# Performance work log

Hardware: AMD Instinct MI355X
Metric: run time of the kernel (lower is better)

## Reference

```python
"""Hybrid decoder layer: macaron SwiGLU pair around a gated parallel token-mixing block.

One layer computes
  x <- x + 1/2 * SwiGLU_1(RMSNorm(x))
  h  = RMSNorm(x)
  one combined projection h @ w_in -> [stick-breaking q,k,v | dilated q,k,v | memory-attn q | 3 branch gates]
  A: stick-breaking attention (6 heads, strictly causal, no softmax, no positions)
  B: LongNet dilated sliding-window softmax attention (3 groups x 2 heads with (w,d) = (128,1),(512,4),(2048,16)),
     QK-norm + shared T5 relative bias; the groups are combined per position by their softmax denominators
  C: cross-attention into 256 memory tokens (4 heads, QK-norm)
  each branch -> D_MODEL, merged by per-channel sigmoid gates from h, then one output projection
  x <- x + merged @ w_out
  x <- x + 1/2 * SwiGLU_2(RMSNorm(x))
Inputs: x (BATCH, SEQ, D_MODEL), mem (BATCH, 256, D_MODEL), weights. Output: (BATCH, SEQ, D_MODEL).
"""
import math
import jax
import jax.numpy as jnp
from jax import lax
import numpy as np

D_MODEL = 1024
BATCH = 4
SEQ = 8192
DEPTH = 1

HEAD_DIM = 64
N_SB_HEADS = 6
DIL_GROUPS = ((128, 1), (512, 4), (2048, 16))
HG = 2
N_DIL_HEADS = HG * len(DIL_GROUPS)
N_X_HEADS = 4
N_MEM = 256
D_FF = 2816
N_BUCKETS = 32
MAX_DISTANCE = 2048
Q_BLOCK = 128
EPS = 1e-6
N_BRANCH = 3
SB_W = N_SB_HEADS * HEAD_DIM
DIL_W = N_DIL_HEADS * HEAD_DIM
DIL_OUT_W = HG * HEAD_DIM
X_W = N_X_HEADS * HEAD_DIM
IN_COLS = 3 * SB_W + 3 * DIL_W + X_W + N_BRANCH * D_MODEL


def _rmsnorm(x, g):
    xf = x.astype(jnp.float32)
    y = xf * lax.rsqrt(jnp.mean(xf * xf, axis=-1, keepdims=True) + EPS)
    return (y * g.astype(jnp.float32)).astype(x.dtype)


def _swiglu(h, w_gu, w_down):
    a, b = jnp.split(h @ w_gu, 2, axis=-1)
    return (jax.nn.silu(a) * b) @ w_down


def _t5_bucket(dist):
    max_exact = N_BUCKETS // 2
    nf = jnp.maximum(dist, 1).astype(jnp.float32)
    large = max_exact + (jnp.log(nf / max_exact) / math.log(MAX_DISTANCE / max_exact)
                         * (N_BUCKETS - max_exact)).astype(jnp.int32)
    large = jnp.minimum(large, N_BUCKETS - 1)
    return jnp.where(dist < max_exact, dist, large)


def _stick_breaking(q, k, v):
    B, S, H, Dh = q.shape
    scale = 1.0 / math.sqrt(Dh)
    s_pos = jnp.arange(S, dtype=jnp.int32)

    def block(t0):
        qb = lax.dynamic_slice_in_dim(q, t0, Q_BLOCK, axis=1)
        z = jnp.einsum('bqhd,bkhd->bhqk', qb, k).astype(jnp.float32) * scale
        t = t0 + jnp.arange(Q_BLOCK, dtype=jnp.int32)
        causal = (s_pos[None, :] < t[:, None])[None, None]
        log_beta = jax.nn.log_sigmoid(z)
        log_keep = jnp.where(causal, jax.nn.log_sigmoid(-z), 0.0)
        after = lax.cumsum(log_keep, axis=3, reverse=True) - log_keep
        a = jnp.where(causal, jnp.exp(log_beta + after), 0.0)
        return jnp.einsum('bhqk,bkhd->bqhd', a.astype(v.dtype), v)

    starts = jnp.arange(S // Q_BLOCK, dtype=jnp.int32) * Q_BLOCK
    o = lax.map(block, starts)
    return o.transpose(1, 0, 2, 3, 4).reshape(B, S, H * Dh)


def _dilated_attention(q, k, v, rel_bias):
    B, S, _, Dh = q.shape
    qs = [q[:, :, g * HG:(g + 1) * HG] for g in range(len(DIL_GROUPS))]
    ks = [k[:, :, g * HG:(g + 1) * HG] for g in range(len(DIL_GROUPS))]
    vs = [v[:, :, g * HG:(g + 1) * HG] for g in range(len(DIL_GROUPS))]
    dists, biases = [], []
    for g, (w, d) in enumerate(DIL_GROUPS):
        dist = d * jnp.arange(w // d + 1, dtype=jnp.int32)
        dists.append(dist)
        tbl = rel_bias[:, g * HG:(g + 1) * HG].astype(jnp.float32)
        biases.append(tbl[_t5_bucket(dist)].T)

    def block(t0):
        t = t0 + jnp.arange(Q_BLOCK, dtype=jnp.int32)
        outs, lses = [], []
        for g in range(len(DIL_GROUPS)):
            qb = lax.dynamic_slice_in_dim(qs[g], t0, Q_BLOCK, axis=1)
            idx = t[:, None] - dists[g][None, :]
            valid = idx >= 0
            idx = jnp.maximum(idx, 0)
            kg = ks[g][:, idx]
            vg = vs[g][:, idx]
            logits = jnp.einsum('bqhd,bqkhd->bhqk', qb, kg).astype(jnp.float32)
            logits = logits + biases[g][None, :, None, :]
            logits = jnp.where(valid[None, None], logits, -jnp.inf)
            lse = jax.nn.logsumexp(logits, axis=-1)
            p = jnp.exp(logits - lse[..., None])
            outs.append(jnp.einsum('bhqk,bqkhd->bqhd', p.astype(vg.dtype), vg).astype(jnp.float32))
            lses.append(lse)
        wts = jax.nn.softmax(jnp.stack(lses, axis=0), axis=0)
        wts = wts.transpose(0, 1, 3, 2)[..., None]
        o = jnp.sum(wts * jnp.stack(outs, axis=0), axis=0)
        return o.astype(q.dtype).reshape(B, Q_BLOCK, HG * Dh)

    starts = jnp.arange(S // Q_BLOCK, dtype=jnp.int32) * Q_BLOCK
    o = lax.map(block, starts)
    return o.transpose(1, 0, 2, 3).reshape(B, S, HG * Dh)


def _memory_attention(q, mk, mv):
    B, S, H, Dh = q.shape
    logits = jnp.einsum('bshd,bmhd->bhsm', q, mk).astype(jnp.float32)
    p = jax.nn.softmax(logits, axis=-1)
    o = jnp.einsum('bhsm,bmhd->bshd', p.astype(mv.dtype), mv)
    return o.reshape(B, S, H * Dh)


def setup_inputs(seed: int = 0) -> dict:
    key = jax.random.key(seed)
    ks = jax.random.split(key, 24)
    f32 = jnp.float32

    def w(k, shape, fan_in, mult=1.0):
        return jax.random.normal(k, shape, f32) * (mult * fan_in ** -0.5)

    def gain(k, shape):
        return 1.0 + 0.05 * jax.random.normal(k, shape, f32)

    return {
        "x": jax.random.normal(ks[0], (BATCH, SEQ, D_MODEL), f32),
        "mem": jax.random.normal(ks[1], (BATCH, N_MEM, D_MODEL), f32),
        "rel_bias": 0.2 * jax.random.normal(ks[2], (N_BUCKETS, N_DIL_HEADS), f32),
        "ffn1_norm": gain(ks[3], (DEPTH, D_MODEL)),
        "ffn1_w_gu": w(ks[4], (DEPTH, D_MODEL, 2 * D_FF), D_MODEL),
        "ffn1_w_down": w(ks[5], (DEPTH, D_FF, D_MODEL), D_FF),
        "mix_norm": gain(ks[6], (DEPTH, D_MODEL)),
        "mem_norm": gain(ks[7], (DEPTH, D_MODEL)),
        "w_in": w(ks[8], (DEPTH, D_MODEL, IN_COLS), D_MODEL),
        "w_mem_kv": w(ks[9], (DEPTH, D_MODEL, 2 * X_W), D_MODEL),
        "dil_q_gain": gain(ks[10], (DEPTH, HEAD_DIM)),
        "dil_k_gain": gain(ks[11], (DEPTH, HEAD_DIM)),
        "x_q_gain": gain(ks[12], (DEPTH, HEAD_DIM)),
        "x_k_gain": gain(ks[13], (DEPTH, HEAD_DIM)),
        "w_br_sb": w(ks[14], (DEPTH, SB_W, D_MODEL), SB_W),
        "w_br_dil": w(ks[15], (DEPTH, DIL_OUT_W, D_MODEL), DIL_OUT_W),
        "w_br_x": w(ks[16], (DEPTH, X_W, D_MODEL), X_W),
        "w_out": w(ks[17], (DEPTH, D_MODEL, D_MODEL), D_MODEL),
        "ffn2_norm": gain(ks[18], (DEPTH, D_MODEL)),
        "ffn2_w_gu": w(ks[19], (DEPTH, D_MODEL, 2 * D_FF), D_MODEL),
        "ffn2_w_down": w(ks[20], (DEPTH, D_FF, D_MODEL), D_FF),
    }


def reference(x, mem, rel_bias, ffn1_norm, ffn1_w_gu, ffn1_w_down, mix_norm, mem_norm, w_in,
              w_mem_kv, dil_q_gain, dil_k_gain, x_q_gain, x_k_gain, w_br_sb, w_br_dil, w_br_x,
              w_out, ffn2_norm, ffn2_w_gu, ffn2_w_down):
    B, S, D = x.shape
    M = mem.shape[1]
    scale = 1.0 / math.sqrt(HEAD_DIM)
    split_at = [int(i) for i in np.cumsum([SB_W, SB_W, SB_W, DIL_W, DIL_W, DIL_W, X_W])]
    for l in range(DEPTH):
        x = x + 0.5 * _swiglu(_rmsnorm(x, ffn1_norm[l]), ffn1_w_gu[l], ffn1_w_down[l])

        h = _rmsnorm(x, mix_norm[l])
        proj = h @ w_in[l]
        q_sb, k_sb, v_sb, q_d, k_d, v_d, q_x, gates = jnp.split(proj, split_at, axis=-1)

        o_sb = _stick_breaking(q_sb.reshape(B, S, N_SB_HEADS, HEAD_DIM),
                               k_sb.reshape(B, S, N_SB_HEADS, HEAD_DIM),
                               v_sb.reshape(B, S, N_SB_HEADS, HEAD_DIM))

        qd = _rmsnorm(q_d.reshape(B, S, N_DIL_HEADS, HEAD_DIM), dil_q_gain[l]) * scale
        kd = _rmsnorm(k_d.reshape(B, S, N_DIL_HEADS, HEAD_DIM), dil_k_gain[l])
        o_dil = _dilated_attention(qd, kd, v_d.reshape(B, S, N_DIL_HEADS, HEAD_DIM), rel_bias)

        mn = _rmsnorm(mem, mem_norm[l])
        mk, mv = jnp.split(mn @ w_mem_kv[l], 2, axis=-1)
        mk = _rmsnorm(mk.reshape(B, M, N_X_HEADS, HEAD_DIM), x_k_gain[l])
        mv = mv.reshape(B, M, N_X_HEADS, HEAD_DIM)
        qx = _rmsnorm(q_x.reshape(B, S, N_X_HEADS, HEAD_DIM), x_q_gain[l]) * scale
        o_x = _memory_attention(qx, mk, mv)

        g = jax.nn.sigmoid(gates.astype(jnp.float32)).reshape(B, S, N_BRANCH, D).astype(x.dtype)
        merged = (g[:, :, 0] * (o_sb @ w_br_sb[l])
                  + g[:, :, 1] * (o_dil @ w_br_dil[l])
                  + g[:, :, 2] * (o_x @ w_br_x[l]))
        x = x + merged @ w_out[l]

        x = x + 0.5 * _swiglu(_rmsnorm(x, ffn2_norm[l]), ffn2_w_gu[l], ffn2_w_down[l])
    return x
```

## Files before the change

kernel.hip:

```cpp
#include <hip/hip_runtime.h>
#include <cstdint>
#include <cstdio>

constexpr int NB = 4, S = 8192, D = 1024, M = NB * S;
constexpr int FF = 2816, NGU = 2 * FF;
constexpr int HD = 64;
constexpr int NQKV = 2560, NGATE = 3072, INCOLS = NQKV + NGATE;
constexpr int NMEM = 256, MROWS = NB * NMEM;
constexpr int NOC = 768;
constexpr float EPS = 1e-6f;
constexpr float LOG2E = 1.4426950408889634f;
constexpr float QSCALE = 0.125f * LOG2E;

typedef unsigned short bf16_t;
__device__ __forceinline__ float bf2f(bf16_t v) { return __uint_as_float(((unsigned)v) << 16); }
__device__ __forceinline__ bf16_t f2bf(float f) { unsigned u = __float_as_uint(f); return (bf16_t)((u + 0x7fffu + ((u >> 16) & 1u)) >> 16); }

constexpr size_t MiB = 1u << 20;
constexpr size_t WS_CTL = 0, CTL_ZERO_BYTES = 1 * MiB;
constexpr size_t WS_SS1 = 256 * 1024, WS_SS2 = 384 * 1024, WS_RSTD0 = 512 * 1024, WS_BIAS = 768 * 1024;
constexpr size_t WS_WGU1 = 2 * MiB, WS_WD1 = 13 * MiB, WS_WIN = 19 * MiB, WS_WGU2 = 30 * MiB, WS_WD2 = 41 * MiB, WS_WOUT = 47 * MiB, WS_WSB = 49 * MiB, WS_WDIL = 50 * MiB, WS_WX = 51 * MiB;
constexpr size_t WS_MK = 54 * MiB, WS_MVT = 55 * MiB;
constexpr size_t WS_XB = 64 * MiB;
constexpr size_t WS_BIG = 128 * MiB;
constexpr size_t WS_G = 288 * MiB;
constexpr size_t WS_END = 480 * MiB;
static_assert(WS_WGU1 + (size_t)NGU * D * 2 <= WS_WD1 && WS_WD1 + (size_t)D * FF * 2 <= WS_WIN && WS_WIN + (size_t)INCOLS * D * 2 <= WS_WGU2 && WS_WGU2 + (size_t)NGU * D * 2 <= WS_WD2 &&
              WS_WD2 + (size_t)D * FF * 2 <= WS_WOUT && WS_WOUT + (size_t)D * D * 2 <= WS_WSB && WS_XB + (size_t)M * D * 2 <= WS_BIG && WS_BIG + (size_t)M * NQKV * 2 <= WS_G && WS_G + (size_t)M * NGATE * 2 <= WS_END, "d_ws map");

__device__ const unsigned char T5B[3][129] = {
 {0,1,2,3,4,5,6,7,8,9,10,11,12,13,14,15,16,16,16,16,16,16,17,17,17,17,17,17,17,17,18,18,18,18,18,18,18,18,18,18,19,19,19,19,19,19,19,19,19,19,19,19,19,19,20,20,20,20,20,20,20,20,20,20,20,20,20,20,20,20,20,20,20,21,21,21,21,21,21,21,21,21,21,21,21,21,21,21,21,21,21,21,21,21,21,21,21,21,21,22,22,22,22,22,22,22,22,22,22,22,22,22,22,22,22,22,22,22,22,22,22,22,22,22,22,22,22,22,22},
 {0,4,8,12,16,16,17,17,18,18,19,19,19,19,20,20,20,20,20,21,21,21,21,21,21,22,22,22,22,22,22,22,22,22,23,23,23,23,23,23,23,23,23,23,23,23,24,24,24,24,24,24,24,24,24,24,24,24,24,24,24,24,25,25,25,25,25,25,25,25,25,25,25,25,25,25,25,25,25,25,25,25,25,26,26,26,26,26,26,26,26,26,26,26,26,26,26,26,26,26,26,26,26,26,26,26,26,26,26,26,26,26,26,27,27,27,27,27,27,27,27,27,27,27,27,27,27,27,27},
 {0,16,18,19,20,21,21,22,22,23,23,23,24,24,24,24,25,25,25,25,25,26,26,26,26,26,26,26,26,27,27,27,27,27,27,27,27,27,27,28,28,28,28,28,28,28,28,28,28,28,28,28,29,29,29,29,29,29,29,29,29,29,29,29,29,29,29,29,29,29,30,30,30,30,30,30,30,30,30,30,30,30,30,30,30,30,30,30,30,30,30,30,30,30,30,31,31,31,31,31,31,31,31,31,31,31,31,31,31,31,31,31,31,31,31,31,31,31,31,31,31,31,31,31,31,31,31,31,31}};

struct Ptrs {
    const float *x, *mem, *rel_bias, *ffn1_norm, *ffn1_w_gu, *ffn1_w_down, *mix_norm, *mem_norm, *w_in, *w_mem_kv,
                *dil_q_gain, *dil_k_gain, *x_q_gain, *x_k_gain, *w_br_sb, *w_br_dil, *w_br_x, *w_out, *ffn2_norm, *ffn2_w_gu, *ffn2_w_down;
    float* out; unsigned char* ws;
};

namespace nv {
__global__ void __launch_bounds__(256) rowprep(const float* x, bf16_t* XB, float* RSTD) {
    const int row = blockIdx.x * 4 + (threadIdx.x >> 6), lane = threadIdx.x & 63;
    const float* xr = x + (size_t)row * D; float s = 0.f;
    for (int c = lane; c < D; c += 64) { const float v = xr[c]; s += v * v; XB[(size_t)row * D + c] = f2bf(v); }
    for (int o = 1; o < 64; o <<= 1) s += __shfl_xor(s, o);
    if (lane == 0) RSTD[row] = 1.0f / sqrtf(s * (1.0f / D) + EPS);
}
__global__ void bias_tab(const float* rel_bias, float* BIAS) {
    const int i = threadIdx.x; if (i >= 129) return;
    for (int g = 0; g < 3; ++g) for (int hh = 0; hh < 2; ++hh) BIAS[(g * 2 + hh) * 129 + i] = rel_bias[T5B[g][i] * 6 + g * 2 + hh] * LOG2E;
}
__device__ __forceinline__ void tile_mm(float (&acc)[4][4], const bf16_t* A, int lda, const float* W, int ldw, int wcol, const float* gain, int K, int row0, float* sA, float* sB) {
    const int tid = threadIdx.x, ty = tid >> 4, tx = tid & 15;
    for (int k0 = 0; k0 < K; k0 += 16) {
        { const int r = tid >> 2, kk = (tid & 3) * 4; const bf16_t* ap = A + (size_t)(row0 + r) * lda + k0 + kk;
          for (int i = 0; i < 4; ++i) sA[(kk + i) * 65 + r] = bf2f(ap[i]); }
        { const int k = tid >> 4, n = (tid & 15) * 4; const float g = gain ? gain[k0 + k] : 1.0f; const float* wp = W + (size_t)(k0 + k) * ldw + wcol + n;
          for (int j = 0; j < 4; ++j) sB[k * 64 + n + j] = wp[j] * g; }
        __syncthreads();
#pragma unroll
        for (int k = 0; k < 16; ++k) { float a[4], b[4];
#pragma unroll
            for (int i = 0; i < 4; ++i) a[i] = sA[k * 65 + ty * 4 + i];
#pragma unroll
            for (int j = 0; j < 4; ++j) b[j] = sB[k * 64 + tx * 4 + j];
#pragma unroll
            for (int i = 0; i < 4; ++i)
#pragma unroll
                for (int j = 0; j < 4; ++j) acc[i][j] += a[i] * b[j]; }
        __syncthreads();
    }
}
#define NV_TILE_DECL __shared__ float sA[16 * 65]; __shared__ float sB[16 * 64]; const int tid = threadIdx.x, ty = tid >> 4, tx = tid & 15; const int row0 = blockIdx.y * 64, col0 = blockIdx.x * 64;
#define NV_ZERO(a) for (int i = 0; i < 4; ++i) for (int j = 0; j < 4; ++j) a[i][j] = 0.f;

__global__ void __launch_bounds__(256) ffn_up(const bf16_t* A, const float* W, const float* gain, const float* RSTD, const float* SS, bf16_t* H) {
    NV_TILE_DECL; float a[4][4], b[4][4]; NV_ZERO(a); NV_ZERO(b);
    tile_mm(a, A, D, W, NGU, col0, gain, D, row0, sA, sB);
    tile_mm(b, A, D, W, NGU, FF + col0, gain, D, row0, sA, sB);
    for (int i = 0; i < 4; ++i) { const int row = row0 + ty * 4 + i; const float r = RSTD ? RSTD[row] : 1.0f / sqrtf(SS[row] * (1.0f / D) + EPS);
        for (int j = 0; j < 4; ++j) { const float av = a[i][j] * r, bv = b[i][j] * r; const float h = av / (1.0f + __expf(-av)) * bv; H[(size_t)row * FF + col0 + tx * 4 + j] = f2bf(h); } }
}
__global__ void __launch_bounds__(256) gemm_res(const bf16_t* A, int lda, int K, const float* W, const float* res, float alpha, float* out, bf16_t* XB, float* SS) {
    NV_TILE_DECL; float a[4][4]; NV_ZERO(a);
    tile_mm(a, A, lda, W, D, col0, nullptr, K, row0, sA, sB);
    for (int i = 0; i < 4; ++i) { const int row = row0 + ty * 4 + i; float s = 0.f;
        for (int j = 0; j < 4; ++j) { const size_t o = (size_t)row * D + col0 + tx * 4 + j; const float v = res[o] + alpha * a[i][j]; out[o] = v; if (XB) XB[o] = f2bf(v); s += v * v; }
        if (SS) { s += __shfl_xor(s, 1); s += __shfl_xor(s, 2); s += __shfl_xor(s, 4); s += __shfl_xor(s, 8); if (tx == 0) atomicAdd(SS + row, s); } }
}
__global__ void __launch_bounds__(256) win(const bf16_t* A, const float* W, const float* gain, const float* SS, const float* gq, const float* gk, const float* gxq, bf16_t* QKV, bf16_t* G) {
    NV_TILE_DECL; float a[4][4]; NV_ZERO(a);
    tile_mm(a, A, D, W, INCOLS, col0, gain, D, row0, sA, sB);
    const int head = col0 / 64;
    for (int i = 0; i < 4; ++i) { const int row = row0 + ty * 4 + i; const float r = 1.0f / sqrtf(SS[row] * (1.0f / D) + EPS); float s = 0.f;
        for (int j = 0; j < 4; ++j) { a[i][j] *= r; s += a[i][j] * a[i][j]; }
        s += __shfl_xor(s, 1); s += __shfl_xor(s, 2); s += __shfl_xor(s, 4); s += __shfl_xor(s, 8);
        const float hr = 1.0f / sqrtf(s * (1.0f / HD) + EPS);
        for (int j = 0; j < 4; ++j) { const int d = tx * 4 + j; float v = a[i][j];
            if (head >= 40) { G[(size_t)row * NGATE + (col0 - NQKV) + d] = f2bf(1.0f / (1.0f + __expf(-v))); continue; }
            if (head < 6) v *= QSCALE;
            else if (head >= 18 && head < 24) v = v * hr * gq[d] * QSCALE;
            else if (head >= 24 && head < 30) v = v * hr * gk[d];
            else if (head >= 36) v = v * hr * gxq[d] * QSCALE;
            QKV[(size_t)row * NQKV + col0 + d] = f2bf(v); } }
}
__global__ void __launch_bounds__(512) memkv(const float* mem, const float* gmem, const float* W, const float* gxk, bf16_t* MK, bf16_t* MVT) {
    __shared__ float sx[D]; __shared__ float red[8];
    const int row = blockIdx.x, tid = threadIdx.x, lane = tid & 63, w = tid >> 6; float s = 0.f;
    for (int c = tid; c < D; c += 512) { const float v = mem[(size_t)row * D + c]; s += v * v; sx[c] = v * gmem[c]; }
    for (int o = 1; o < 64; o <<= 1) s += __shfl_xor(s, o);
    if (lane == 0) red[w] = s; __syncthreads();
    float tot = 0.f; for (int i = 0; i < 8; ++i) tot += red[i];
    const float r = 1.0f / sqrtf(tot * (1.0f / D) + EPS);
    float acc = 0.f; for (int k = 0; k < D; ++k) acc += sx[k] * W[(size_t)k * 512 + tid];
    acc *= r;
    const int b = row / NMEM, m = row % NMEM, head = w & 3, d = lane;
    if (w < 4) { float q = acc * acc; for (int o = 1; o < 64; o <<= 1) q += __shfl_xor(q, o);
        MK[(size_t)row * 256 + head * 64 + d] = f2bf(acc / sqrtf(q * (1.0f / HD) + EPS) * gxk[d]); }
    else MVT[((size_t)(b * 4 + head) * 64 + d) * NMEM + m] = f2bf(acc);
}
__device__ __forceinline__ void load_row64(float (&v)[64], const bf16_t* p) {
    const uint4* p4 = (const uint4*)p;
#pragma unroll
    for (int i = 0; i < 8; ++i) { const uint4 u = p4[i]; const unsigned w[4] = {u.x, u.y, u.z, u.w};
#pragma unroll
        for (int j = 0; j < 4; ++j) { v[i * 8 + j * 2] = __uint_as_float(w[j] << 16); v[i * 8 + j * 2 + 1] = __uint_as_float(w[j] & 0xffff0000u); } }
}
__global__ void __launch_bounds__(64) sb_attn(const bf16_t* QKV, bf16_t* OC) {
    const int t = blockIdx.x * 64 + threadIdx.x, h = blockIdx.y, b = blockIdx.z;
    float q[64], o[64]; load_row64(q, QKV + (size_t)(b * S + t) * NQKV + h * 64);
#pragma unroll
    for (int d = 0; d < 64; ++d) o[d] = 0.f;
    float after = 0.f;
    for (int s = blockIdx.x * 64 + 62; s >= 0; --s) {
        const bf16_t* kp = QKV + (size_t)(b * S + s) * NQKV + 384 + h * 64; const bf16_t* vp = kp + 384;
        float kv[64]; load_row64(kv, kp); float z = 0.f;
#pragma unroll
        for (int d = 0; d < 64; ++d) z += q[d] * kv[d];
        const float e = exp2f(-fabsf(z)), l2 = log2f(1.0f + e), sp = fmaxf(z, 0.f) + l2, lb = z - sp;
        const bool on = s < t; const float a = on ? exp2f(lb + after) : 0.f; if (on) after -= sp;
        load_row64(kv, vp);
#pragma unroll
        for (int d = 0; d < 64; ++d) o[d] += a * kv[d];
    }
    bf16_t* op = OC + (size_t)(b * S + t) * NOC + h * 64;
#pragma unroll
    for (int d = 0; d < 64; ++d) op[d] = f2bf(o[d]);
}
__global__ void __launch_bounds__(64) dil_attn(const bf16_t* QKV, const float* BIAS, bf16_t* OC) {
    const int t = blockIdx.x * 64 + threadIdx.x, hh = blockIdx.y, b = blockIdx.z;
    float o[64];
#pragma unroll
    for (int d = 0; d < 64; ++d) o[d] = 0.f;
    float mx = -1e30f, Z = 0.f;
    for (int g = 0; g < 3; ++g) { const int dl = g == 0 ? 1 : (g == 1 ? 4 : 16); const int head = g * 2 + hh;
        float q[64]; load_row64(q, QKV + (size_t)(b * S + t) * NQKV + 1152 + head * 64);
        for (int i = 0; i <= 128; ++i) { const int pos = t - dl * i; if (pos < 0) break;
            const bf16_t* kp = QKV + (size_t)(b * S + pos) * NQKV + 1536 + head * 64; float kv[64]; load_row64(kv, kp); float z = 0.f;
#pragma unroll
            for (int d = 0; d < 64; ++d) z += q[d] * kv[d];
            z += BIAS[(g * 2 + hh) * 129 + i];
            const float mn = fmaxf(mx, z), al = exp2f(mx - mn), p = exp2f(z - mn); mx = mn; Z = Z * al + p;
            load_row64(kv, kp + 384);
#pragma unroll
            for (int d = 0; d < 64; ++d) o[d] = o[d] * al + p * kv[d]; } }
    const float rz = 1.0f / Z; bf16_t* op = OC + (size_t)(b * S + t) * NOC + 384 + hh * 64;
#pragma unroll
    for (int d = 0; d < 64; ++d) op[d] = f2bf(o[d] * rz);
}
__global__ void __launch_bounds__(64) mem_attn(const bf16_t* QKV, const bf16_t* MK, const bf16_t* MVT, bf16_t* OC) {
    const int t = blockIdx.x * 64 + threadIdx.x, head = blockIdx.y, b = blockIdx.z;
    float q[64], o[64]; load_row64(q, QKV + (size_t)(b * S + t) * NQKV + 2304 + head * 64);
#pragma unroll
    for (int d = 0; d < 64; ++d) o[d] = 0.f;
    float mx = -1e30f, Z = 0.f;
    for (int m = 0; m < NMEM; ++m) { float kv[64]; load_row64(kv, MK + (size_t)(b * NMEM + m) * 256 + head * 64); float z = 0.f;
#pragma unroll
        for (int d = 0; d < 64; ++d) z += q[d] * kv[d];
        const float mn = fmaxf(mx, z), al = exp2f(mx - mn), p = exp2f(z - mn); mx = mn; Z = Z * al + p;
#pragma unroll
        for (int d = 0; d < 64; ++d) o[d] = o[d] * al + p * bf2f(MVT[((size_t)(b * 4 + head) * 64 + d) * NMEM + m]); }
    const float rz = 1.0f / Z; bf16_t* op = OC + (size_t)(b * S + t) * NOC + 512 + head * 64;
#pragma unroll
    for (int d = 0; d < 64; ++d) op[d] = f2bf(o[d] * rz);
}
__global__ void __launch_bounds__(256) merge(const bf16_t* OC, const float* Wsb, const float* Wdil, const float* Wx, bf16_t* G) {
    NV_TILE_DECL; float a0[4][4], a1[4][4], a2[4][4]; NV_ZERO(a0); NV_ZERO(a1); NV_ZERO(a2);
    tile_mm(a0, OC, NOC, Wsb, D, col0, nullptr, 384, row0, sA, sB);
    tile_mm(a1, OC + 384, NOC, Wdil, D, col0, nullptr, 128, row0, sA, sB);
    tile_mm(a2, OC + 512, NOC, Wx, D, col0, nullptr, 256, row0, sA, sB);
    for (int i = 0; i < 4; ++i) { const int row = row0 + ty * 4 + i;
        for (int j = 0; j < 4; ++j) { bf16_t* gp = G + (size_t)row * NGATE + col0 + tx * 4 + j;
            const float v = bf2f(gp[0]) * a0[i][j] + bf2f(gp[D]) * a1[i][j] + bf2f(gp[2 * D]) * a2[i][j]; gp[0] = f2bf(v); } }
}
}

namespace pg8 {
#define PG8_LAS __attribute__((address_space(3)))
typedef short bf16x8 __attribute__((ext_vector_type(8)));
typedef float f32x4 __attribute__((ext_vector_type(4)));
typedef float f32x2 __attribute__((ext_vector_type(2)));
typedef unsigned u32x4 __attribute__((ext_vector_type(4)));
typedef unsigned u32x2 __attribute__((ext_vector_type(2)));
constexpr int BM = 256, BK = 64, HALF = 128, HTB = HALF * BK * 2  , STAGE_BYTES = 8 * HTB, NXCD = 8, WGM = 8;

__host__ __device__ __forceinline__ int lds_byte(int r, int c) { const int st = (r >> 4) * 2 + (c >> 5), rr = r & 15, cc = c & 31, ob = rr * 64 + cc * 2; return st * 1024 + (ob ^ (((ob >> 9) & 1) << 5)); }
__host__ __device__ __forceinline__ void stage_rc(int b, int& R, int& C) { const int st = b / 1024, sb = b % 1024, swz = sb ^ (((sb >> 9) & 1) << 5); R = (st >> 1) * 16 + swz / 64; C = (st & 1) * 32 + (swz % 64) / 2; }
__host__ __device__ __forceinline__ int perm32(int rho) { const int n = rho >> 4, i = rho & 15; return 8 * (i >> 2) + 4 * n + (i & 3); }

struct Unit { int pm, pn; };
struct Gemm { const bf16_t* A; const bf16_t* Bt; int M, N, K, lda; };

struct StaticOrder {
    int nM, nN, nwg, G, c;
    __host__ __device__ void init(int M_, int N_, int G_, int c_) { nM = M_ / BM; nN = N_ / BM; nwg = nM * nN; G = G_; c = c_; }
    __host__ __device__ bool next(int i, Unit& u) const {
        const long L = (long)i * G + c; if (L >= nwg) return false;
        int wgid = (int)L; { const int q = nwg / NXCD, r = nwg % NXCD, xcd = wgid % NXCD, off = wgid / NXCD; wgid = (xcd < r ? xcd * (q + 1) : r * (q + 1) + (xcd - r) * q) + off; }
        const int nig = WGM * nN, gid = wgid / nig, fm = gid * WGM, gsz = (nM - fm) < WGM ? (nM - fm) : WGM;
        u.pm = fm + ((wgid % nig) % gsz); u.pn = (wgid % nig) / gsz; return true;
    }
};

__device__ __forceinline__ unsigned cvt_pk_bf16(float lo, float hi) { unsigned r; asm volatile("v_cvt_pk_bf16_f32 %0, %1, %2" : "=v"(r) : "v"(lo), "v"(hi)); return r; }
__device__ __forceinline__ float fast_sigmoid(float v) { return __builtin_amdgcn_rcpf(1.0f + __builtin_amdgcn_exp2f(-LOG2E * v)); }
__device__ __forceinline__ float row_rstd(const float* rstd, const float* ss, int row) { return rstd ? rstd[row] : 1.0f / sqrtf(ss[row] * (1.0f / D) + EPS); }

struct EpiFfnUp {
    static constexpr bool PERM = true;
    bf16_t* H; const float* rstd; const float* ss;
    __device__ __forceinline__ void operator()(const f32x4 (&acc)[2][2][4][2], const Unit& u, int wr, int wc, int fr, int fq) const {
        const int row0 = u.pm * BM + wr * 64 + fr, col0 = u.pn * 128 + wc * 32 + 8 * fq;
#pragma unroll
        for (int ai = 0; ai < 2; ++ai)
#pragma unroll
            for (int m = 0; m < 4; ++m) { const int row = row0 + ai * HALF + m * 16; const float r = row_rstd(rstd, ss, row); float h[8];
#pragma unroll
                for (int n = 0; n < 2; ++n)
#pragma unroll
                    for (int i = 0; i < 4; ++i) { const float a = acc[ai][0][m][n][i] * r, b = acc[ai][1][m][n][i] * r; h[n * 4 + i] = a * fast_sigmoid(a) * b; }
                u32x4 w; w.x = cvt_pk_bf16(h[0], h[1]); w.y = cvt_pk_bf16(h[2], h[3]); w.z = cvt_pk_bf16(h[4], h[5]); w.w = cvt_pk_bf16(h[6], h[7]);
                *(u32x4*)(H + (size_t)row * FF + col0) = w; }
    }
};
struct EpiRes {
    static constexpr bool PERM = false;
    const float* res; float* out; bf16_t* xb; float* ss; float alpha;
    __device__ __forceinline__ void operator()(const f32x4 (&acc)[2][2][4][2], const Unit& u, int wr, int wc, int fr, int fq) const {
        const int row0 = u.pm * BM + wr * 64 + fr, col0 = u.pn * BM + wc * 32 + 4 * fq;
#pragma unroll
        for (int ai = 0; ai < 2; ++ai)
#pragma unroll
            for (int m = 0; m < 4; ++m) { const int row = row0 + ai * HALF + m * 16; const size_t off = (size_t)row * D + col0; float s = 0.f; f32x4 rv[2][2];
#pragma unroll
                for (int bj = 0; bj < 2; ++bj)
#pragma unroll
                    for (int n = 0; n < 2; ++n) rv[bj][n] = *(const f32x4*)(res + off + bj * HALF + n * 16);
#pragma unroll
                for (int bj = 0; bj < 2; ++bj)
#pragma unroll
                    for (int n = 0; n < 2; ++n) { const f32x4 o = rv[bj][n] + acc[ai][bj][m][n] * alpha; *(f32x4*)(out + off + bj * HALF + n * 16) = o;
                        s += (o[0] * o[0] + o[1] * o[1]) + (o[2] * o[2] + o[3] * o[3]);
                        if (xb) { u32x2 w; w.x = cvt_pk_bf16(o[0], o[1]); w.y = cvt_pk_bf16(o[2], o[3]); *(u32x2*)(xb + off + bj * HALF + n * 16) = w; } }
                if (ss) { s += __shfl_xor(s, 16); s += __shfl_xor(s, 32); if (fq == 0) atomicAdd(ss + row, s); }
                asm volatile("" ::: "memory"); }
    }
};
struct EpiWin {
    static constexpr bool PERM = true;
    bf16_t* QKV; bf16_t* G; const float* ss1; const float *gq, *gk, *gxq;
    __device__ __forceinline__ void operator()(const f32x4 (&acc)[2][2][4][2], const Unit& u, int wr, int wc, int fr, int fq) const {
        const int row0 = u.pm * BM + wr * 64 + fr;
        if (u.pn >= 10) {
            const int col0 = (u.pn - 10) * BM + wc * 32 + 8 * fq;
#pragma unroll
            for (int ai = 0; ai < 2; ++ai)
#pragma unroll
                for (int m = 0; m < 4; ++m) { const int row = row0 + ai * HALF + m * 16; const float r = row_rstd(nullptr, ss1, row);
#pragma unroll
                    for (int bj = 0; bj < 2; ++bj) { const f32x4 v0 = acc[ai][bj][m][0] * r, v1 = acc[ai][bj][m][1] * r; u32x4 w;
                        w.x = cvt_pk_bf16(fast_sigmoid(v0[0]), fast_sigmoid(v0[1])); w.y = cvt_pk_bf16(fast_sigmoid(v0[2]), fast_sigmoid(v0[3]));
                        w.z = cvt_pk_bf16(fast_sigmoid(v1[0]), fast_sigmoid(v1[1])); w.w = cvt_pk_bf16(fast_sigmoid(v1[2]), fast_sigmoid(v1[3]));
                        *(u32x4*)(G + (size_t)row * NGATE + col0 + bj * HALF) = w; } }
            return;
        }
        const int head = 4 * u.pn + wc;
        const bool norm = (head >= 18 && head < 30) || head >= 36;
        const float* gain = (head >= 18 && head < 24) ? gq : (head >= 24 && head < 30) ? gk : (head >= 36) ? gxq : nullptr;
        const float cs = (head < 6 || (head >= 18 && head < 24) || head >= 36) ? QSCALE : 1.0f;
        f32x4 mul[2][2];
#pragma unroll
        for (int bj = 0; bj < 2; ++bj)
#pragma unroll
            for (int n = 0; n < 2; ++n) { f32x4 g = {1.f, 1.f, 1.f, 1.f}; if (gain) g = *(const f32x4*)(gain + 32 * bj + 8 * fq + 4 * n); mul[bj][n] = g * cs; }
#pragma unroll
        for (int ai = 0; ai < 2; ++ai)
#pragma unroll
            for (int m = 0; m < 4; ++m) { const int row = row0 + ai * HALF + m * 16; const float r = row_rstd(nullptr, ss1, row); f32x4 v[2][2]; float s = 0.f;
#pragma unroll
                for (int bj = 0; bj < 2; ++bj)
#pragma unroll
                    for (int n = 0; n < 2; ++n) { v[bj][n] = acc[ai][bj][m][n] * r; const f32x4 t = v[bj][n]; s += (t[0] * t[0] + t[1] * t[1]) + (t[2] * t[2] + t[3] * t[3]); }
                float hr = 1.0f;
                if (norm) { s += __shfl_xor(s, 16); s += __shfl_xor(s, 32); hr = 1.0f / sqrtf(s * (1.0f / HD) + EPS); }
#pragma unroll
                for (int bj = 0; bj < 2; ++bj) { const f32x4 v0 = v[bj][0] * mul[bj][0] * hr, v1 = v[bj][1] * mul[bj][1] * hr; u32x4 w;
                    w.x = cvt_pk_bf16(v0[0], v0[1]); w.y = cvt_pk_bf16(v0[2], v0[3]); w.z = cvt_pk_bf16(v1[0], v1[1]); w.w = cvt_pk_bf16(v1[2], v1[3]);
                    *(u32x4*)(QKV + (size_t)row * NQKV + head * 64 + bj * 32 + 8 * fq) = w; } }
    }
};
template <int STEP> struct EpiBranch {
    static constexpr bool PERM = false;
    bf16_t* G; float* macc;
    __device__ __forceinline__ void operator()(const f32x4 (&acc)[2][2][4][2], const Unit& u, int wr, int wc, int fr, int fq) const {
        const int row0 = u.pm * BM + wr * 64 + fr, col0 = u.pn * BM + wc * 32 + 4 * fq;
#pragma unroll
        for (int ai = 0; ai < 2; ++ai)
#pragma unroll
            for (int m = 0; m < 4; ++m) { const int row = row0 + ai * HALF + m * 16;
#pragma unroll
                for (int bj = 0; bj < 2; ++bj)
#pragma unroll
                    for (int n = 0; n < 2; ++n) { const int col = col0 + bj * HALF + n * 16; bf16_t* gp = G + (size_t)row * NGATE + col; float* mp = macc + (size_t)row * D + col;
                        const u32x2 gw = *(const u32x2*)(gp + STEP * D);
                        const f32x4 g = {__uint_as_float(gw.x << 16), __uint_as_float(gw.x & 0xffff0000u), __uint_as_float(gw.y << 16), __uint_as_float(gw.y & 0xffff0000u)};
                        f32x4 v = g * acc[ai][bj][m][n];
                        if (STEP > 0) v += *(const f32x4*)mp;
                        if (STEP < 2) *(f32x4*)mp = v;
                        else { u32x2 w; w.x = cvt_pk_bf16(v[0], v[1]); w.y = cvt_pk_bf16(v[2], v[3]); *(u32x2*)gp = w; } }
                asm volatile("" ::: "memory"); }
    }
};

template <class Epi, class Sched>
__device__ __forceinline__ void gemm_phase(PG8_LAS unsigned char* lds, const Gemm g, const Sched& S, const Epi& E, const int wid  ) {
    int lane; asm volatile("v_mbcnt_lo_u32_b32 %0, -1, 0\n\tv_mbcnt_hi_u32_b32 %0, -1, %0" : "=v"(lane));
    const int tid = wid * 64 + lane, wr = wid >> 2, wc = wid & 3, fr = lane & 15, fq = lane >> 4;
    const int K = g.K, nt = K / BK, lda = g.lda;
    unsigned voffA[2], voffB[2];
#pragma unroll
    for (int i = 0; i < 2; ++i) { int R, C; stage_rc(tid * 16 + i * 8192, R, C); const int Rb = Epi::PERM ? ((R & ~31) + perm32(R & 31)) : R;
        voffA[i] = (unsigned)(R * lda + C) * 2u; voffB[i] = (unsigned)(Rb * K + C) * 2u; }
    const size_t kstep = (size_t)(BK * 2);
    const size_t hsA = (size_t)HALF * lda * 2, hsB = (size_t)HALF * K * 2;
    const size_t tsA = 2 * hsA, tsB = 2 * hsB;
    const unsigned ldsw = (unsigned)wid * 1024u;
    const int aoff = lds_byte(wr * 64 + fr, fq * 8), boff = lds_byte(wc * 32 + fr, fq * 8);
#define PG8_SA(b, h) (((b) * 2 + (h)) * HTB)
#define PG8_SB(b, h) ((4 + (b) * 2 + (h)) * HTB)
#define PG8_STAGE(bufoff, gbase, voff) do { _Pragma("unroll") for (int _i = 0; _i < 2; ++_i) \
        __builtin_amdgcn_global_load_lds((const unsigned*)((const char*)(gbase) + (voff)[_i]), (PG8_LAS unsigned*)(lds + (bufoff) + ldsw + _i * 8192), 16, 0, 0); } while (0)
#define PG8_LDA(dst, b, h) do { _Pragma("unroll") for (int m = 0; m < 4; ++m) _Pragma("unroll") for (int k = 0; k < 2; ++k) dst[m][k] = *(const PG8_LAS bf16x8*)(lds + PG8_SA(b, h) + aoff + m * 2048 + k * 1024); } while (0)
#define PG8_LDB(dst, b, h) do { _Pragma("unroll") for (int n = 0; n < 2; ++n) _Pragma("unroll") for (int k = 0; k < 2; ++k) dst[n][k] = *(const PG8_LAS bf16x8*)(lds + PG8_SB(b, h) + boff + n * 2048 + k * 1024); } while (0)
#define PG8_MMA(ai, bj, At, Bt) do { __builtin_amdgcn_s_setprio(1); _Pragma("unroll") for (int m = 0; m < 4; ++m) _Pragma("unroll") for (int n = 0; n < 2; ++n) _Pragma("unroll") for (int k = 0; k < 2; ++k) \
        acc[ai][bj][m][n] = __builtin_amdgcn_mfma_f32_16x16x32_bf16(Bt[n][k], At[m][k], acc[ai][bj][m][n], 0, 0, 0); __builtin_amdgcn_s_setprio(0); } while (0)
#define PG8_WAIT_V(n) asm volatile("s_waitcnt vmcnt(" #n ")" ::: "memory")
#define PG8_WAIT_L(n) asm volatile("s_waitcnt lgkmcnt(" #n ")" ::: "memory")
#define PG8_BAR __builtin_amdgcn_s_barrier()
#define PG8_SCHED __builtin_amdgcn_sched_barrier(0)
    Unit cur, nxt; int ui = 0;
    if (!S.next(0, cur)) return;
    f32x4 acc[2][2][4][2];
#pragma unroll
    for (int a = 0; a < 2; ++a)
#pragma unroll
        for (int b = 0; b < 2; ++b)
#pragma unroll
            for (int m = 0; m < 4; ++m)
#pragma unroll
                for (int n = 0; n < 2; ++n) acc[a][b][m][n] = (f32x4){0.f, 0.f, 0.f, 0.f};
    bf16x8 At[4][2], B0[2][2], B1[2][2];
    const char* cA = (const char*)g.A + (size_t)cur.pm * tsA; const char* cB = (const char*)g.Bt + (size_t)cur.pn * tsB;
    PG8_STAGE(PG8_SB(0, 0), cB, voffB); PG8_STAGE(PG8_SB(0, 1), cB + hsB, voffB); PG8_STAGE(PG8_SA(0, 0), cA, voffA); PG8_STAGE(PG8_SA(0, 1), cA + hsA, voffA);
    if (wr == 1) PG8_BAR;
    PG8_WAIT_V(2); PG8_BAR;
    PG8_STAGE(PG8_SB(1, 0), cB + kstep, voffB); PG8_STAGE(PG8_SA(1, 0), cA + kstep, voffA); PG8_STAGE(PG8_SB(1, 1), cB + hsB + kstep, voffB);
    PG8_WAIT_V(6); PG8_BAR;
    for (;;) {
        const bool has_next = S.next(ui + 1, nxt);
        const char* nA = has_next ? (const char*)g.A + (size_t)nxt.pm * tsA : cA; const char* nB = has_next ? (const char*)g.Bt + (size_t)nxt.pn * tsB : cB;
        for (int t = 0; t < nt; t += 2) {
            const bool last = (t == nt - 2);
            const char* a1 = cA + (size_t)(t + 1) * kstep;
            const char* a2 = last ? nA : cA + (size_t)(t + 2) * kstep; const char* b2 = last ? nB : cB + (size_t)(t + 2) * kstep;
            const char* a3 = a2 + kstep; const char* b3 = b2 + kstep;
            PG8_LDB(B0, 0, 0); PG8_LDB(B1, 0, 1); PG8_SCHED; PG8_LDA(At, 0, 0); PG8_STAGE(PG8_SA(1, 1), a1 + hsA, voffA);
            PG8_WAIT_V(8); PG8_WAIT_L(0); PG8_BAR; PG8_MMA(0, 0, At, B0); PG8_MMA(0, 1, At, B1); PG8_BAR; PG8_SCHED;
            PG8_LDA(At, 0, 1); PG8_STAGE(PG8_SB(0, 0), b2, voffB); PG8_STAGE(PG8_SB(0, 1), b2 + hsB, voffB); PG8_STAGE(PG8_SA(0, 0), a2, voffA);
            PG8_WAIT_V(8); PG8_WAIT_L(0); PG8_BAR; PG8_MMA(1, 0, At, B0); PG8_MMA(1, 1, At, B1); PG8_BAR; PG8_SCHED;
            PG8_LDB(B0, 1, 0); PG8_LDB(B1, 1, 1); PG8_SCHED; PG8_LDA(At, 1, 0); PG8_STAGE(PG8_SA(0, 1), a2 + hsA, voffA);
            PG8_WAIT_V(8); PG8_WAIT_L(0); PG8_BAR; PG8_MMA(0, 0, At, B0); PG8_MMA(0, 1, At, B1); PG8_BAR; PG8_SCHED;
            PG8_LDA(At, 1, 1); PG8_STAGE(PG8_SB(1, 0), b3, voffB); PG8_STAGE(PG8_SB(1, 1), b3 + hsB, voffB); PG8_STAGE(PG8_SA(1, 0), a3, voffA);
            PG8_WAIT_V(8); PG8_WAIT_L(0); PG8_BAR; PG8_MMA(1, 0, At, B0); PG8_MMA(1, 1, At, B1); PG8_BAR; PG8_SCHED;
        }
        if (wr == 0) PG8_BAR;
        E(acc, cur, wr, wc, fr, fq);
        if (!has_next) break;
#pragma unroll
        for (int a = 0; a < 2; ++a)
#pragma unroll
            for (int b = 0; b < 2; ++b)
#pragma unroll
                for (int m = 0; m < 4; ++m)
#pragma unroll
                    for (int n = 0; n < 2; ++n) acc[a][b][m][n] = (f32x4){0.f, 0.f, 0.f, 0.f};
        cur = nxt; cA = nA; cB = nB; ++ui;
        if (wr == 1) PG8_BAR;
    }
    PG8_WAIT_V(0);
    PG8_BAR;
#undef PG8_SA
#undef PG8_SB
#undef PG8_STAGE
#undef PG8_LDA
#undef PG8_LDB
#undef PG8_MMA
#undef PG8_WAIT_V
#undef PG8_WAIT_L
#undef PG8_BAR
#undef PG8_SCHED
}
}

namespace att {
#define ATT_LAS __attribute__((address_space(3)))
typedef short bf16x8 __attribute__((ext_vector_type(8)));
typedef short s16x4 __attribute__((ext_vector_type(4)));
typedef float f32x16 __attribute__((ext_vector_type(16)));
typedef unsigned u32x2 __attribute__((ext_vector_type(2)));
typedef unsigned u32x4 __attribute__((ext_vector_type(4)));
constexpr int VSTRIDE = 192, VSTAGE = 32 * VSTRIDE;
constexpr int TBLN = 132;
constexpr int LDS_TBL = 0, LDS_VST = 4096, LDS_BYTES = LDS_VST + 8 * VSTAGE;
constexpr float NEG = -1e30f;
__device__ __forceinline__ int crow(int r, int hi) { return (r & 3) + 8 * (r >> 2) + 4 * hi; }
__device__ __forceinline__ unsigned cvtpk(float lo, float hi) { unsigned r; asm volatile("v_cvt_pk_bf16_f32 %0, %1, %2" : "=v"(r) : "v"(lo), "v"(hi)); return r; }

__device__ __forceinline__ void load_frag4(bf16x8 (&f)[4], const bf16_t* rowp, int hi) {
#pragma unroll
    for (int d0 = 0; d0 < 4; ++d0) f[d0] = *(const bf16x8*)(rowp + d0 * 16 + hi * 8);
}
__device__ __forceinline__ f32x16 qk_tile(const bf16x8 (&kf)[4], const bf16x8 (&qf)[4]) {
    f32x16 s = {0.f, 0.f, 0.f, 0.f, 0.f, 0.f, 0.f, 0.f, 0.f, 0.f, 0.f, 0.f, 0.f, 0.f, 0.f, 0.f};
#pragma unroll
    for (int d0 = 0; d0 < 4; ++d0) s = __builtin_amdgcn_mfma_f32_32x32x16_bf16(kf[d0], qf[d0], s, 0, 0, 0);
    return s;
}
__device__ __forceinline__ void stage_v(ATT_LAS unsigned char* vst, const bf16_t* vrow, int lane) {
    const u32x4* src = (const u32x4*)(vrow + (lane & 1) * 32);
    const u32x4 t0 = src[0], t1 = src[1], t2 = src[2], t3 = src[3];
    ATT_LAS u32x4* dst = (ATT_LAS u32x4*)(vst + (lane >> 1) * VSTRIDE + (lane & 1) * 64);
    dst[0] = t0; dst[1] = t1; dst[2] = t2; dst[3] = t3;
}
typedef short v4i16_t __attribute__((ext_vector_type(4)));
__device__ __forceinline__ s16x4 vtr(ATT_LAS const unsigned char* p) { return __builtin_bit_cast(s16x4, __builtin_amdgcn_ds_read_tr16_b64_v4i16((ATT_LAS v4i16_t*)p)); }
__device__ __forceinline__ void pv_lds(f32x16 (&o)[2], ATT_LAS const unsigned char* vb, const bf16x8 (&pw)[2]) {
#pragma unroll
    for (int s = 0; s < 2; ++s)
#pragma unroll
        for (int d0 = 0; d0 < 2; ++d0) { const s16x4 lo = vtr(vb + (16 * s) * VSTRIDE + 64 * d0), hi = vtr(vb + (16 * s + 8) * VSTRIDE + 64 * d0);
            const bf16x8 vf = {lo[0], lo[1], lo[2], lo[3], hi[0], hi[1], hi[2], hi[3]};
            o[d0] = __builtin_amdgcn_mfma_f32_32x32x16_bf16(vf, pw[s], o[d0], 0, 0, 0); }
}
__device__ __forceinline__ void pack_p(bf16x8 (&pw)[2], const f32x16& p) {
#pragma unroll
    for (int s = 0; s < 2; ++s) { u32x4 w; w.x = cvtpk(p[8 * s], p[8 * s + 1]); w.y = cvtpk(p[8 * s + 2], p[8 * s + 3]); w.z = cvtpk(p[8 * s + 4], p[8 * s + 5]); w.w = cvtpk(p[8 * s + 6], p[8 * s + 7]);
        pw[s] = __builtin_bit_cast(bf16x8, w); }
}
__device__ __forceinline__ void softmax_step(f32x16& p, float& m, float& zl, f32x16 (&o)[2]) {
    float tm = fmaxf(fmaxf(p[0], p[1]), fmaxf(p[2], p[3]));
#pragma unroll
    for (int r = 4; r < 16; r += 4) tm = fmaxf(tm, fmaxf(fmaxf(p[r], p[r + 1]), fmaxf(p[r + 2], p[r + 3])));
    tm = fmaxf(tm, __shfl_xor(tm, 32));
    const float mn = fmaxf(m, tm), al = __builtin_amdgcn_exp2f(m - mn); m = mn;
    float s = 0.f;
#pragma unroll
    for (int r = 0; r < 16; ++r) { p[r] = __builtin_amdgcn_exp2f(p[r] - mn); s += p[r]; }
    zl = zl * al + s;
#pragma unroll
    for (int d0 = 0; d0 < 2; ++d0)
#pragma unroll
        for (int r = 0; r < 16; ++r) o[d0][r] *= al;
}
__device__ __forceinline__ void store_o(const f32x16 (&o)[2], float scale, bf16_t* orow, int hi) {
#pragma unroll
    for (int d0 = 0; d0 < 2; ++d0)
#pragma unroll
        for (int g = 0; g < 4; ++g) { u32x2 w; w.x = cvtpk(o[d0][4 * g] * scale, o[d0][4 * g + 1] * scale); w.y = cvtpk(o[d0][4 * g + 2] * scale, o[d0][4 * g + 3] * scale);
            *(u32x2*)(orow + 32 * d0 + 8 * g + 4 * hi) = w; }
}

__device__ __forceinline__ void sb_unit(int id, const bf16_t* QKV, bf16_t* OC, ATT_LAS unsigned char* vst, int lane) {
    const int bh = id >> 8, qt = id & 255, b = bh / 6, h = bh - 6 * b, t0 = qt * 32, i = lane & 31, hi = lane >> 5;
    const bf16_t* base = QKV + (size_t)b * S * NQKV + h * 64;
    bf16x8 qf[4]; load_frag4(qf, base + (size_t)(t0 + i) * NQKV, hi);
    f32x16 o[2];
#pragma unroll
    for (int r = 0; r < 16; ++r) { o[0][r] = 0.f; o[1][r] = 0.f; }
    ATT_LAS const unsigned char* vb = vst + (4 * hi + ((lane & 15) >> 2)) * VSTRIDE + ((lane >> 4) & 1) * 32 + (lane & 3) * 8;
    float c = 0.f;
    for (int k0 = t0; k0 >= 0; k0 -= 32) {
        bf16x8 kf[4]; load_frag4(kf, base + 384 + (size_t)(k0 + i) * NQKV, hi);
        asm volatile("s_waitcnt lgkmcnt(0)" ::: "memory");
        stage_v(vst, base + 768 + (size_t)(k0 + (lane >> 1)) * NQKV, lane);
        f32x16 z = qk_tile(kf, qf);
        float w[16];
        const bool diag = (k0 == t0);
#pragma unroll
        for (int r = 0; r < 16; ++r) { const float zz = z[r], e = __builtin_amdgcn_exp2f(-fabsf(zz)), l2 = __builtin_amdgcn_logf(1.0f + e);
            float sp = fmaxf(zz, 0.f) + l2, lb = fminf(zz, 0.f) - l2;
            if (diag && !(crow(r, hi) < i)) { sp = 0.f; lb = NEG; }
            w[r] = sp; z[r] = lb; }
        float a[16], T[4], Tp[4];
#pragma unroll
        for (int g = 0; g < 4; ++g) { a[4 * g + 3] = 0.f; a[4 * g + 2] = w[4 * g + 3]; a[4 * g + 1] = a[4 * g + 2] + w[4 * g + 2]; a[4 * g] = a[4 * g + 1] + w[4 * g + 1]; T[g] = a[4 * g] + w[4 * g]; }
#pragma unroll
        for (int g = 0; g < 4; ++g) Tp[g] = __shfl_xor(T[g], 32);
        const float p3 = T[3] + Tp[3], p2 = T[2] + Tp[2], p1 = T[1] + Tp[1], p0 = T[0] + Tp[0];
        float cum[4]; cum[3] = 0.f; cum[2] = p3; cum[1] = p3 + p2; cum[0] = cum[1] + p1; const float total = cum[0] + p0;
        f32x16 p;
#pragma unroll
        for (int g = 0; g < 4; ++g) { const float bg = c - cum[g] - (hi == 0 ? Tp[g] : 0.f);
#pragma unroll
            for (int j = 0; j < 4; ++j) p[4 * g + j] = __builtin_amdgcn_exp2f(z[4 * g + j] + (bg - a[4 * g + j])); }
        c -= total;
        bf16x8 pw[2]; pack_p(pw, p);
        asm volatile("s_waitcnt lgkmcnt(0)" ::: "memory");
        pv_lds(o, vb, pw);
        if (__all(c < -150.0f)) break;
    }
    store_o(o, 1.0f, OC + (size_t)(b * S + t0 + i) * NOC + h * 64, hi);
}

__device__ __forceinline__ void dil_unit(int id, const bf16_t* QKV, bf16_t* OC, ATT_LAS const float* tbl, ATT_LAS unsigned char* vst, int lane) {
    const int b = id >> 9, hh = (id >> 8) & 1, blk = (id >> 4) & 15, res = id & 15, i = lane & 31, hi = lane >> 5;
    const int tb = 512 * blk + res, tq = tb + 16 * i;
    const bf16_t* base = QKV + (size_t)b * S * NQKV;
    f32x16 o[2];
#pragma unroll
    for (int r = 0; r < 16; ++r) { o[0][r] = 0.f; o[1][r] = 0.f; }
    ATT_LAS const unsigned char* vb = vst + (4 * hi + ((lane & 15) >> 2)) * VSTRIDE + ((lane >> 4) & 1) * 32 + (lane & 3) * 8;
    float m = NEG, zl = 0.f;
    for (int g = 2; g >= 0; --g) {
        const int sh = 2 * g, sq = 16 >> sh, head = 2 * g + hh, rg = tb & ((1 << sh) - 1), Jb = tb >> sh, ntile = (31 * sq + 129 + 31) >> 5;
        bf16x8 qf[4]; load_frag4(qf, base + (size_t)tq * NQKV + 1152 + head * 64, hi);
        ATT_LAS const float* tb_g = tbl + (g * 2 + hh) * TBLN + 1;
        for (int kt = 0; kt < ntile; ++kt) {
            const int Jt0 = Jb - 128 + 32 * kt;
            if (Jt0 + 31 < 0) continue;
            { int J = Jt0 + i; J = J < 0 ? 0 : J; J = J > ((S >> sh) - 1) ? ((S >> sh) - 1) : J;
              bf16x8 kf[4]; load_frag4(kf, base + (size_t)(rg + (J << sh)) * NQKV + 1536 + head * 64, hi);
              int J2 = Jt0 + (lane >> 1); J2 = J2 < 0 ? 0 : J2; J2 = J2 > ((S >> sh) - 1) ? ((S >> sh) - 1) : J2;
              asm volatile("s_waitcnt lgkmcnt(0)" ::: "memory");
              stage_v(vst, base + (size_t)(rg + (J2 << sh)) * NQKV + 1920 + head * 64, lane);
              f32x16 p = qk_tile(kf, qf);
              const int c0 = sq * i + 128 - 32 * kt - 4 * hi;
#pragma unroll
              for (int r = 0; r < 16; ++r) { const int kk = (r & 3) + 8 * (r >> 2); int idx = c0 - kk; idx = idx < -1 ? -1 : idx; idx = idx > 129 ? 129 : idx;
                  float bv = tb_g[idx]; if (Jt0 + 4 * hi + kk < 0) bv = NEG; p[r] += bv; }
              softmax_step(p, m, zl, o);
              bf16x8 pw[2]; pack_p(pw, p);
              asm volatile("s_waitcnt lgkmcnt(0)" ::: "memory");
              pv_lds(o, vb, pw); }
        }
    }
    const float Z = zl + __shfl_xor(zl, 32);
    store_o(o, 1.0f / Z, OC + (size_t)(b * S + tq) * NOC + 384 + hh * 64, hi);
}

__device__ __forceinline__ void mem_unit(int id, const bf16_t* QKV, const bf16_t* MK, const bf16_t* MVT, bf16_t* OC, int lane) {
    const int b = id >> 10, head = (id >> 8) & 3, qt = id & 255, t0 = qt * 32, i = lane & 31, hi = lane >> 5;
    bf16x8 qf[4]; load_frag4(qf, QKV + (size_t)(b * S + t0 + i) * NQKV + 2304 + head * 64, hi);
    f32x16 o[2];
#pragma unroll
    for (int r = 0; r < 16; ++r) { o[0][r] = 0.f; o[1][r] = 0.f; }
    float m = NEG, zl = 0.f;
    const bf16_t* vtb = MVT + ((size_t)(b * 4 + head) * 64 + i) * NMEM + 4 * hi;
    for (int kt = 0; kt < 8; ++kt) {
        bf16x8 kf[4]; load_frag4(kf, MK + (size_t)(b * NMEM + 32 * kt + i) * 256 + head * 64, hi);
        u32x2 vlo[2][2], vhi[2][2];
#pragma unroll
        for (int s = 0; s < 2; ++s)
#pragma unroll
            for (int d0 = 0; d0 < 2; ++d0) { const bf16_t* vp = vtb + (size_t)d0 * 32 * NMEM + 32 * kt + 16 * s; vlo[s][d0] = *(const u32x2*)vp; vhi[s][d0] = *(const u32x2*)(vp + 8); }
        f32x16 p = qk_tile(kf, qf);
        softmax_step(p, m, zl, o);
        bf16x8 pw[2]; pack_p(pw, p);
#pragma unroll
        for (int s = 0; s < 2; ++s)
#pragma unroll
            for (int d0 = 0; d0 < 2; ++d0) { const u32x4 w = {vlo[s][d0].x, vlo[s][d0].y, vhi[s][d0].x, vhi[s][d0].y};
                o[d0] = __builtin_amdgcn_mfma_f32_32x32x16_bf16(__builtin_bit_cast(bf16x8, w), pw[s], o[d0], 0, 0, 0); }
    }
    const float Z = zl + __shfl_xor(zl, 32);
    store_o(o, 1.0f / Z, OC + (size_t)(b * S + t0 + i) * NOC + 512 + head * 64, hi);
}
}

constexpr int RING_OFF = 0, RING_BYTES = 131072;
constexpr int LDSCTL_OFF = RING_BYTES, MISC_OFF = LDSCTL_OFF + 320;
constexpr int LDS_BYTES = 147456;
static_assert(att::LDS_BYTES <= RING_BYTES && pg8::STAGE_BYTES <= RING_BYTES && MISC_OFF + 128 <= LDS_BYTES, "LDS map");
#define GAS __attribute__((address_space(1)))
#define LAS __attribute__((address_space(3)))
typedef unsigned v4u __attribute__((ext_vector_type(4)));
typedef float f32x4 __attribute__((ext_vector_type(4)));
typedef GAS unsigned gu32;
#define LDS_WAIT() asm volatile("s_waitcnt lgkmcnt(0)" ::: "memory")
constexpr int CW_BAR = 4096;
#define XB_TMO      128
#define XB_XCNT(j)  (256  + 64 * (j))
#define XB_XSUB(j)  (1280 + 64 * (j))
#define XB_XGEN(j)  (2304 + 64 * (j))
#define XB_TOP      3328
#define XB_TOPGEN   3392
#define XCD_BAR_WORDS 3456
#define XB_SPIN_CAP (1u << 18)

__device__ __forceinline__ unsigned xb_ld(unsigned* p)              { return __hip_atomic_load(p, __ATOMIC_RELAXED, __HIP_MEMORY_SCOPE_AGENT); }
__device__ __forceinline__ unsigned xb_add(unsigned* p, unsigned v) { return __hip_atomic_fetch_add(p, v, __ATOMIC_RELAXED, __HIP_MEMORY_SCOPE_AGENT); }
__device__ __forceinline__ unsigned xb_xcc_id() { return (unsigned)__builtin_amdgcn_s_getreg((3 << 11) | 20) & 0xFu; }
#define XB_SPIN(cond, bar) do { unsigned _sp = 0; while (cond) { __builtin_amdgcn_s_sleep(1); \
    if ((++_sp & 255u) == 0u) { if (xb_ld(&(bar)[XB_TMO])) break; if (_sp > XB_SPIN_CAP) { atomicAdd(&(bar)[XB_TMO], 1u); break; } } } } while (0)

struct XcdBarrier {
    unsigned* bar; unsigned x;
    volatile LAS unsigned* st;
};

__device__ __forceinline__ XcdBarrier xcd_barrier_post(unsigned* bar, volatile LAS unsigned* st) {
    XcdBarrier b; b.bar = bar; b.x = xb_xcc_id(); b.st = st;
    if (threadIdx.x == 0) (void)xb_add(&bar[XB_XCNT(b.x)], 1u);
    return b;
}
__device__ __forceinline__ void xcd_barrier_complete(unsigned* bar, unsigned x, unsigned& nloc, unsigned& nx) {
    const unsigned G = gridDim.x * gridDim.y * gridDim.z;
    unsigned sum, cnt, mine, sp = 0u;
    for (;;) {
        sum = 0u; cnt = 0u; mine = 0u;
#pragma unroll
        for (unsigned j = 0; j < 16; ++j) { const unsigned c = xb_ld(&bar[XB_XCNT(j)]); sum += c; cnt += (c > 0u) ? 1u : 0u; mine = (j == x) ? c : mine; }
        if (sum == G) break;
        __builtin_amdgcn_s_sleep(1);
        if ((++sp & 255u) == 0u) { if (xb_ld(&bar[XB_TMO])) break; if (sp > XB_SPIN_CAP) { atomicAdd(&bar[XB_TMO], 1u); break; } }
    }
    nloc = mine > 0u ? mine : 1u; nx = cnt > 0u ? cnt : 1u;
}

__device__ __forceinline__ void xcd_barrier(const XcdBarrier& b) {
    asm volatile("s_waitcnt vmcnt(0)" ::: "memory");
    __syncthreads();
    if (threadIdx.x == 0) {
        unsigned* bar = b.bar;
        __builtin_amdgcn_s_waitcnt(0);
        unsigned nloc = b.st[0], nx = b.st[1];
        if (nloc == 0u) { xcd_barrier_complete(bar, b.x, nloc, nx); b.st[0] = nloc; b.st[1] = nx; }
        const unsigned old = xb_add(&bar[XB_XSUB(b.x)], 1u);
        const unsigned gen = old / nloc;
        if (old + 1u == (gen + 1u) * nloc) {
            __builtin_amdgcn_fence(__ATOMIC_RELEASE, "agent");
            asm volatile("s_waitcnt vmcnt(0)" ::: "memory");
            const unsigned og = xb_add(&bar[XB_TOP], 1u);
            const unsigned tg = og / nx;
            if (og + 1u == (tg + 1u) * nx) xb_add(&bar[XB_TOPGEN], 1u);
            else XB_SPIN(xb_ld(&bar[XB_TOPGEN]) == tg, bar);
            __builtin_amdgcn_fence(__ATOMIC_ACQUIRE, "agent");
            xb_add(&bar[XB_XGEN(b.x)], 1u);
            asm volatile("s_waitcnt vmcnt(0)" ::: "memory");
        } else {
            XB_SPIN(xb_ld(&bar[XB_XGEN(b.x)]) == gen, bar);
            __builtin_amdgcn_fence(__ATOMIC_ACQUIRE, "agent");
            asm volatile("s_waitcnt vmcnt(0)" ::: "memory");
        }
    }
    __syncthreads();

}

struct Frame {
    LAS unsigned char* lds;
    volatile LAS unsigned* MISC;
    gu32* ctl;
    int tid, lane, wave, vcu, G;
};

__device__ __forceinline__ unsigned pk2(float lo, float hi) { return (unsigned)f2bf(lo) | ((unsigned)f2bf(hi) << 16); }
__device__ __forceinline__ int dest_row(int kind, int n0) {
    if (kind == 1) return n0 < FF ? (n0 >> 7) * 256 + (n0 & 127) : ((n0 - FF) >> 7) * 256 + 128 + ((n0 - FF) & 127);
    if (kind == 2) return n0 < NQKV ? (n0 & ~255) + (((n0 >> 5) & 1) << 7) + (((n0 >> 6) & 3) << 5) : n0;
    return n0;
}
__device__ __forceinline__ void p0_transpose_item(const float* W, const float* gain, int K, int N, bf16_t* WT, int kind, LAS float* scr, int item, int lane) {
    const int nblk = N / 32, kb = item / nblk, nb = item % nblk, k0 = 64 * kb, n0 = 32 * nb;
#pragma unroll 8
    for (int i = 0; i < 32; ++i) { const int kk = 2 * i + (lane >> 5); const float g = gain ? gain[k0 + kk] : 1.0f; scr[kk * 33 + (lane & 31)] = W[(size_t)(k0 + kk) * N + n0 + (lane & 31)] * g; }
    LDS_WAIT(); asm volatile("" ::: "memory");
    const int c = lane & 7, r0 = dest_row(kind, n0);
#pragma unroll
    for (int j = 0; j < 4; ++j) { const int n = (lane >> 3) + 8 * j; const LAS float* s = scr + (8 * c) * 33 + n;
        v4u o; o.x = pk2(s[0 * 33], s[1 * 33]); o.y = pk2(s[2 * 33], s[3 * 33]); o.z = pk2(s[4 * 33], s[5 * 33]); o.w = pk2(s[6 * 33], s[7 * 33]);
        *(GAS v4u*)(WT + (size_t)(r0 + n) * K + k0 + 8 * c) = o; }
    LDS_WAIT(); asm volatile("" ::: "memory");
}
__device__ __forceinline__ float wave_sum(float v) {
#pragma unroll
    for (int o = 1; o < 64; o <<= 1) v += __shfl_xor(v, o);
    return v;
}
__device__ __forceinline__ void p0_row(const float* xrow, bf16_t* orow, float* rstd, int lane) {
    const GAS f32x4* xr = (const GAS f32x4*)xrow + lane;
    f32x4 v[4]; float s = 0.f;
#pragma unroll
    for (int j = 0; j < 4; ++j) { v[j] = xr[64 * j]; s += (v[j].x * v[j].x + v[j].y * v[j].y) + (v[j].z * v[j].z + v[j].w * v[j].w); }
    s = wave_sum(s);
    GAS unsigned long long* o8 = (GAS unsigned long long*)orow + lane;
#pragma unroll
    for (int j = 0; j < 4; ++j) o8[64 * j] = (unsigned long long)pk2(v[j].x, v[j].y) | ((unsigned long long)pk2(v[j].z, v[j].w) << 32);
    if (lane == 0) *rstd = 1.0f / sqrtf(s * (1.0f / D) + EPS);
}
struct WItem { const float* W; const float* gain; bf16_t* WT; int K, N, kind; };
__device__ __forceinline__ void p0_prologue(Frame& F, const Ptrs& P) {
    unsigned char* ws = P.ws;
    {
        LAS float* sx = (LAS float*)(F.lds); LAS float* red = sx + 4 * D;
        for (int r0 = 4 * F.vcu; r0 < MROWS; r0 += 4 * F.G) {
            if (F.wave < 4) { float s = 0.f; const float* mr = P.mem + (size_t)(r0 + F.wave) * D;
                for (int c = F.lane; c < D; c += 64) { const float v = mr[c]; s += v * v; sx[F.wave * D + c] = v * P.mem_norm[c]; }
                s = wave_sum(s); if (F.lane == 0) red[F.wave] = 1.0f / sqrtf(s * (1.0f / D) + EPS); }
            __syncthreads();
            float a0 = 0.f, a1 = 0.f, a2 = 0.f, a3 = 0.f; const float* wp = P.w_mem_kv + F.tid;
#pragma unroll 8
            for (int k = 0; k < D; ++k) { const float w = wp[(size_t)k * 512]; a0 += sx[k] * w; a1 += sx[D + k] * w; a2 += sx[2 * D + k] * w; a3 += sx[3 * D + k] * w; }
            float av[4] = {a0 * red[0], a1 * red[1], a2 * red[2], a3 * red[3]};
            const int head = F.wave & 3, d = F.lane;
#pragma unroll
            for (int r = 0; r < 4; ++r) { const int row = r0 + r, b = row / NMEM, mi = row % NMEM;
                if (F.wave < 4) { const float q = wave_sum(av[r] * av[r]); ((bf16_t*)(ws + WS_MK))[(size_t)row * 256 + head * 64 + d] = f2bf(av[r] / sqrtf(q * (1.0f / HD) + EPS) * P.x_k_gain[d]); }
                else ((bf16_t*)(ws + WS_MVT))[((size_t)(b * 4 + head) * 64 + d) * NMEM + mi] = f2bf(av[r]); }
            __syncthreads();
        }
    }
    if (F.vcu == 0 && F.tid < 129) { float* BIAS = (float*)(ws + WS_BIAS);
        for (int g = 0; g < 3; ++g) for (int hh = 0; hh < 2; ++hh) BIAS[(g * 2 + hh) * 129 + F.tid] = P.rel_bias[T5B[g][F.tid] * 6 + g * 2 + hh] * LOG2E; }
    LAS float* scr = (LAS float*)(F.lds + 32768 + F.wave * 12288);
    const int gw = F.vcu * 8 + F.wave, NGW = F.G * 8;
    const WItem items[9] = {
        {P.ffn1_w_gu, P.ffn1_norm, (bf16_t*)(ws + WS_WGU1), D, NGU, 1}, {P.w_in, P.mix_norm, (bf16_t*)(ws + WS_WIN), D, INCOLS, 2}, {P.ffn2_w_gu, P.ffn2_norm, (bf16_t*)(ws + WS_WGU2), D, NGU, 1},
        {P.ffn1_w_down, nullptr, (bf16_t*)(ws + WS_WD1), FF, D, 0}, {P.ffn2_w_down, nullptr, (bf16_t*)(ws + WS_WD2), FF, D, 0}, {P.w_out, nullptr, (bf16_t*)(ws + WS_WOUT), D, D, 0},
        {P.w_br_sb, nullptr, (bf16_t*)(ws + WS_WSB), 384, D, 0}, {P.w_br_dil, nullptr, (bf16_t*)(ws + WS_WDIL), 128, D, 0}, {P.w_br_x, nullptr, (bf16_t*)(ws + WS_WX), 256, D, 0}};
    int itbase = 0;
#pragma unroll
    for (int w = 0; w < 9; ++w) { const int n_it = (items[w].K / 64) * (items[w].N / 32);
        int first = (gw - itbase % NGW + NGW) % NGW;
        for (int it = first; it < n_it; it += NGW) p0_transpose_item(items[w].W, items[w].gain, items[w].K, items[w].N, items[w].WT, items[w].kind, scr, it, F.lane);
        itbase += n_it; }
    for (int m = gw; m < M; m += NGW) p0_row(P.x + (size_t)m * D, (bf16_t*)(ws + WS_XB) + (size_t)m * D, (float*)(ws + WS_RSTD0) + m, F.lane);
}

constexpr int NPHASE = 9;
struct Args { Ptrs P; int ph_lo, ph_hi, use_bar, pad; };
__global__ void __launch_bounds__(512, 2) mega_fwd(Args args) {
    extern __shared__ __attribute__((aligned(16))) unsigned char lds[];
    Frame F;
    F.lds = (LAS unsigned char*)lds;
    F.MISC = (volatile LAS unsigned*)(F.lds + MISC_OFF);
    F.tid = threadIdx.x; F.lane = F.tid & 63; F.wave = __builtin_amdgcn_readfirstlane(F.tid >> 6);
    F.G = gridDim.x; { const int bx = blockIdx.x; F.vcu = (F.G % 8 == 0) ? (bx % 8) * (F.G / 8) + bx / 8 : bx; }
    const Ptrs& P = args.P;
    unsigned char* ws = P.ws;
    F.ctl = (gu32*)(ws + WS_CTL);
    for (int u = F.tid; u < (LDS_BYTES - LDSCTL_OFF) / 4; u += 512) ((LAS unsigned*)(F.lds + LDSCTL_OFF))[u] = 0u;
    __syncthreads();
    XcdBarrier bar; bar.bar = (unsigned*)(F.ctl + CW_BAR); bar.x = 0; bar.st = nullptr;
    if (args.use_bar) bar = xcd_barrier_post((unsigned*)(F.ctl + CW_BAR), F.MISC + 8);
    const int lo = args.ph_lo, hi = args.ph_hi;
#define IN(k) (lo <= (k) && (k) < hi)
#define SEAM(k) do { if (IN(k) && IN((k) + 1)) xcd_barrier(bar); } while (0)
    bf16_t *XB = (bf16_t*)(ws + WS_XB), *OC = XB, *H = (bf16_t*)(ws + WS_BIG), *QKV = H, *G = (bf16_t*)(ws + WS_G);
    float *MACC = (float*)(ws + WS_BIG), *SS1 = (float*)(ws + WS_SS1), *SS2 = (float*)(ws + WS_SS2), *RSTD0 = (float*)(ws + WS_RSTD0);
    const int cblk = (int)blockIdx.x;

    if (IN(0)) { p0_prologue(F, P); } SEAM(0);
    if (IN(1)) { pg8::Gemm g{XB, (const bf16_t*)(ws + WS_WGU1), M, NGU, D, D}; pg8::StaticOrder So; So.init(M, NGU, F.G, cblk);
        pg8::EpiFfnUp E{H, RSTD0, nullptr}; pg8::gemm_phase(F.lds, g, So, E, F.wave); } SEAM(1);
    if (IN(2)) { pg8::Gemm g{H, (const bf16_t*)(ws + WS_WD1), M, D, FF, FF}; pg8::StaticOrder So; So.init(M, D, F.G, cblk);
        pg8::EpiRes E{P.x, P.out, XB, SS1, 0.5f}; pg8::gemm_phase(F.lds, g, So, E, F.wave); } SEAM(2);
    if (IN(3)) { pg8::Gemm g{XB, (const bf16_t*)(ws + WS_WIN), M, INCOLS, D, D}; pg8::StaticOrder So; So.init(M, INCOLS, F.G, cblk);
        pg8::EpiWin E{QKV, G, SS1, P.dil_q_gain, P.dil_k_gain, P.x_q_gain}; pg8::gemm_phase(F.lds, g, So, E, F.wave); } SEAM(3);
    if (IN(4)) {
        LAS float* tbl = (LAS float*)(F.lds + att::LDS_TBL); const float* BIAS = (const float*)(ws + WS_BIAS);
        for (int e = F.tid; e < 6 * att::TBLN; e += 512) { const int t = e / att::TBLN, s = e % att::TBLN; tbl[e] = (s >= 1 && s <= 129) ? BIAS[t * 129 + s - 1] : att::NEG; }
        __syncthreads();
        LAS unsigned char* vst = F.lds + att::LDS_VST + F.wave * att::VSTAGE;
        const int gw = F.vcu * 8 + F.wave, NGW = F.G * 8;
        for (int id = gw; id < 2048; id += NGW) att::dil_unit(id, QKV, OC, tbl, vst, F.lane);
        for (int id = gw; id < 4096; id += NGW) att::mem_unit(id, QKV, (const bf16_t*)(ws + WS_MK), (const bf16_t*)(ws + WS_MVT), OC, F.lane);
        for (int id = gw; id < 6144; id += NGW) att::sb_unit(id, QKV, OC, vst, F.lane);
        asm volatile("s_waitcnt vmcnt(0) lgkmcnt(0)" ::: "memory"); __syncthreads();
    } SEAM(4);
    if (IN(5)) { pg8::StaticOrder So; So.init(M, D, F.G, cblk);
        { pg8::Gemm g{OC, (const bf16_t*)(ws + WS_WSB), M, D, 384, NOC}; pg8::EpiBranch<0> E{G, MACC}; pg8::gemm_phase(F.lds, g, So, E, F.wave); }
        { pg8::Gemm g{OC + 384, (const bf16_t*)(ws + WS_WDIL), M, D, 128, NOC}; pg8::EpiBranch<1> E{G, MACC}; pg8::gemm_phase(F.lds, g, So, E, F.wave); }
        { pg8::Gemm g{OC + 512, (const bf16_t*)(ws + WS_WX), M, D, 256, NOC}; pg8::EpiBranch<2> E{G, MACC}; pg8::gemm_phase(F.lds, g, So, E, F.wave); } } SEAM(5);
    if (IN(6)) { pg8::Gemm g{G, (const bf16_t*)(ws + WS_WOUT), M, D, D, NGATE}; pg8::StaticOrder So; So.init(M, D, F.G, cblk);
        pg8::EpiRes E{P.out, P.out, XB, SS2, 1.0f}; pg8::gemm_phase(F.lds, g, So, E, F.wave); } SEAM(6);
    if (IN(7)) { pg8::Gemm g{XB, (const bf16_t*)(ws + WS_WGU2), M, NGU, D, D}; pg8::StaticOrder So; So.init(M, NGU, F.G, cblk);
        pg8::EpiFfnUp E{H, nullptr, SS2}; pg8::gemm_phase(F.lds, g, So, E, F.wave); } SEAM(7);
    if (IN(8)) { pg8::Gemm g{H, (const bf16_t*)(ws + WS_WD2), M, D, FF, FF}; pg8::StaticOrder So; So.init(M, D, F.G, cblk);
        pg8::EpiRes E{P.out, P.out, nullptr, nullptr, 0.5f}; pg8::gemm_phase(F.lds, g, So, E, F.wave); }
#undef IN
#undef SEAM
}

#ifndef MEGA_MASK
#define MEGA_MASK 0x1ff
#endif
#ifndef ONE_LAUNCH
#define ONE_LAUNCH 1
#endif
extern "C" void kernel_launch(void* const* d_in, const int* in_sizes, int n_in, void* d_out, int out_size, void* d_ws, size_t ws_size, hipStream_t stream) {
    static int grid = 0;
    if (grid == 0) {
        if (n_in != 21 || out_size != M * D || ws_size < WS_END) { fprintf(stderr, "kernel_launch: unexpected shapes (n_in %d out %d ws %zu)\n", n_in, out_size, ws_size); grid = -1; return; }
        int dev = 0, cus = 0, per_cu = 0;
        if (hipGetDevice(&dev) != hipSuccess || hipDeviceGetAttribute(&cus, hipDeviceAttributeMultiprocessorCount, dev) != hipSuccess) { grid = -1; return; }
        if (hipFuncSetAttribute((const void*)mega_fwd, hipFuncAttributeMaxDynamicSharedMemorySize, LDS_BYTES) != hipSuccess) { fprintf(stderr, "kernel_launch: hipFuncSetAttribute failed\n"); grid = -1; return; }
        if (hipOccupancyMaxActiveBlocksPerMultiprocessor(&per_cu, (const void*)mega_fwd, 512, LDS_BYTES) != hipSuccess || per_cu < 1) { fprintf(stderr, "kernel_launch: occupancy query says %d blocks per CU\n", per_cu); grid = -1; (void)hipGetLastError(); return; }
        (void)hipGetLastError();
        grid = cus;
    }
    if (grid < 0) return;
    Args a{};
    { const float** pp = (const float**)&a.P; for (int i = 0; i < 21; ++i) pp[i] = (const float*)d_in[i]; }
    a.P.out = (float*)d_out; a.P.ws = (unsigned char*)d_ws;
    unsigned char* ws = a.P.ws; const Ptrs& P = a.P;
    (void)hipMemsetAsync(ws + WS_CTL, 0, CTL_ZERO_BYTES, stream);
    if (ONE_LAUNCH && MEGA_MASK == 0x1ff) { a.ph_lo = 0; a.ph_hi = NPHASE; a.use_bar = 1; hipLaunchKernelGGL(mega_fwd, dim3(grid), dim3(512), LDS_BYTES, stream, a); return; }
    float *SS1 = (float*)(ws + WS_SS1), *SS2 = (float*)(ws + WS_SS2), *RSTD0 = (float*)(ws + WS_RSTD0), *BIAS = (float*)(ws + WS_BIAS);
    bf16_t *MK = (bf16_t*)(ws + WS_MK), *MVT = (bf16_t*)(ws + WS_MVT), *XB = (bf16_t*)(ws + WS_XB), *OC = XB, *H = (bf16_t*)(ws + WS_BIG), *QKV = H, *G = (bf16_t*)(ws + WS_G);
    for (int p = 0; p < NPHASE; ++p) {
        const bool mega = (MEGA_MASK >> p) & 1;
        if (mega || (p == 0 && MEGA_MASK != 0)) { a.ph_lo = p; a.ph_hi = p + 1; a.use_bar = 0; hipLaunchKernelGGL(mega_fwd, dim3(grid), dim3(512), LDS_BYTES, stream, a); }
        if (mega) continue;
        switch (p) {
        case 0: nv::rowprep<<<M / 4, 256, 0, stream>>>(P.x, XB, RSTD0); nv::bias_tab<<<1, 192, 0, stream>>>(P.rel_bias, BIAS); nv::memkv<<<MROWS, 512, 0, stream>>>(P.mem, P.mem_norm, P.w_mem_kv, P.x_k_gain, MK, MVT); break;
        case 1: nv::ffn_up<<<dim3(FF / 64, M / 64), 256, 0, stream>>>(XB, P.ffn1_w_gu, P.ffn1_norm, RSTD0, nullptr, H); break;
        case 2: nv::gemm_res<<<dim3(D / 64, M / 64), 256, 0, stream>>>(H, FF, FF, P.ffn1_w_down, P.x, 0.5f, P.out, XB, SS1); break;
        case 3: nv::win<<<dim3(INCOLS / 64, M / 64), 256, 0, stream>>>(XB, P.w_in, P.mix_norm, SS1, P.dil_q_gain, P.dil_k_gain, P.x_q_gain, QKV, G); break;
        case 4: nv::sb_attn<<<dim3(S / 64, 6, NB), 64, 0, stream>>>(QKV, OC); nv::dil_attn<<<dim3(S / 64, 2, NB), 64, 0, stream>>>(QKV, BIAS, OC); nv::mem_attn<<<dim3(S / 64, 4, NB), 64, 0, stream>>>(QKV, MK, MVT, OC); break;
        case 5: nv::merge<<<dim3(D / 64, M / 64), 256, 0, stream>>>(OC, P.w_br_sb, P.w_br_dil, P.w_br_x, G); break;
        case 6: nv::gemm_res<<<dim3(D / 64, M / 64), 256, 0, stream>>>(G, NGATE, D, P.w_out, P.out, 1.0f, P.out, XB, SS2); break;
        case 7: nv::ffn_up<<<dim3(FF / 64, M / 64), 256, 0, stream>>>(XB, P.ffn2_w_gu, P.ffn2_norm, nullptr, SS2, H); break;
        case 8: nv::gemm_res<<<dim3(D / 64, M / 64), 256, 0, stream>>>(H, FF, FF, P.ffn2_w_down, P.out, 0.5f, P.out, nullptr, nullptr); break;
        }
    }
}
```

Before: 2.069 ms.

## Double-buffer K/V tiles through LDS in attention units and rework prologue

The stick-breaking, dilated and memory attention units now prefetch the next K and V tile into registers while computing the current one. Each tile is staged through a per-wave LDS buffer so K fragments come from LDS and V goes through the transpose read path. The dilated loop is flattened into a single 33-tile loop across groups. The memory K/V prologue becomes a split-K per-wave reduction, x-row normalisation handles two rows per iteration, and bf16 packing uses a compiler builtin instead of inline asm. The aim is to hide global latency in attention and speed up the prologue, at the cost of more LDS and registers per wave and added repeat/debug macros.

```diff
diff --git a/kernel.hip b/kernel.hip
--- a/kernel.hip
+++ b/kernel.hip
@@ -223,7 +223,8 @@
     }
 };
 
-__device__ __forceinline__ unsigned cvt_pk_bf16(float lo, float hi) { unsigned r; asm volatile("v_cvt_pk_bf16_f32 %0, %1, %2" : "=v"(r) : "v"(lo), "v"(hi)); return r; }
+typedef float f32x2_t __attribute__((ext_vector_type(2))); typedef __bf16 bf16x2_t __attribute__((ext_vector_type(2)));
+__device__ __forceinline__ unsigned cvt_pk_bf16(float lo, float hi) { const f32x2_t v = {lo, hi}; return __builtin_bit_cast(unsigned, __builtin_convertvector(v, bf16x2_t)); }
 __device__ __forceinline__ float fast_sigmoid(float v) { return __builtin_amdgcn_rcpf(1.0f + __builtin_amdgcn_exp2f(-LOG2E * v)); }
 __device__ __forceinline__ float row_rstd(const float* rstd, const float* ss, int row) { return rstd ? rstd[row] : 1.0f / sqrtf(ss[row] * (1.0f / D) + EPS); }
 
@@ -430,12 +431,15 @@
 typedef float f32x16 __attribute__((ext_vector_type(16)));
 typedef unsigned u32x2 __attribute__((ext_vector_type(2)));
 typedef unsigned u32x4 __attribute__((ext_vector_type(4)));
+constexpr int KSTRIDE = 144, KSTAGE = 32 * KSTRIDE;
 constexpr int VSTRIDE = 192, VSTAGE = 32 * VSTRIDE;
+constexpr int WSTAGE = KSTAGE + VSTAGE;
 constexpr int TBLN = 132;
-constexpr int LDS_TBL = 0, LDS_VST = 4096, LDS_BYTES = LDS_VST + 8 * VSTAGE;
+constexpr int LDS_TBL = 0, LDS_VST = 4096, LDS_BYTES = LDS_VST + 8 * WSTAGE;
 constexpr float NEG = -1e30f;
 __device__ __forceinline__ int crow(int r, int hi) { return (r & 3) + 8 * (r >> 2) + 4 * hi; }
-__device__ __forceinline__ unsigned cvtpk(float lo, float hi) { unsigned r; asm volatile("v_cvt_pk_bf16_f32 %0, %1, %2" : "=v"(r) : "v"(lo), "v"(hi)); return r; }
+typedef float f32x2_t __attribute__((ext_vector_type(2))); typedef __bf16 bf16x2_t __attribute__((ext_vector_type(2)));
+__device__ __forceinline__ unsigned cvtpk(float lo, float hi) { const f32x2_t v = {lo, hi}; return __builtin_bit_cast(unsigned, __builtin_convertvector(v, bf16x2_t)); }
 
 __device__ __forceinline__ void load_frag4(bf16x8 (&f)[4], const bf16_t* rowp, int hi) {
 #pragma unroll
@@ -447,11 +451,20 @@
     for (int d0 = 0; d0 < 4; ++d0) s = __builtin_amdgcn_mfma_f32_32x32x16_bf16(kf[d0], qf[d0], s, 0, 0, 0);
     return s;
 }
-__device__ __forceinline__ void stage_v(ATT_LAS unsigned char* vst, const bf16_t* vrow, int lane) {
-    const u32x4* src = (const u32x4*)(vrow + (lane & 1) * 32);
-    const u32x4 t0 = src[0], t1 = src[1], t2 = src[2], t3 = src[3];
-    ATT_LAS u32x4* dst = (ATT_LAS u32x4*)(vst + (lane >> 1) * VSTRIDE + (lane & 1) * 64);
-    dst[0] = t0; dst[1] = t1; dst[2] = t2; dst[3] = t3;
+struct TileRegs { u32x4 k[4], v[4]; };
+template <class KRow, class VRow> __device__ __forceinline__ void load_tile(TileRegs& t, KRow krow, VRow vrow, int lane) {
+#pragma unroll
+    for (int j = 0; j < 4; ++j) { const int r = 8 * j + (lane >> 3); t.k[j] = *(const u32x4*)(krow(r) + (lane & 7) * 8); t.v[j] = *(const u32x4*)(vrow(r) + (lane & 7) * 8); }
+}
+__device__ __forceinline__ void stage_tile(ATT_LAS unsigned char* st, const TileRegs& t, int lane) {
+#pragma unroll
+    for (int j = 0; j < 4; ++j) { const int r = 8 * j + (lane >> 3);
+        *(ATT_LAS u32x4*)(st + r * KSTRIDE + (lane & 7) * 16) = t.k[j]; *(ATT_LAS u32x4*)(st + KSTAGE + r * VSTRIDE + (lane & 7) * 16) = t.v[j]; }
+}
+__device__ __forceinline__ void read_kfrag(bf16x8 (&kf)[4], ATT_LAS const unsigned char* st, int lane) {
+    ATT_LAS const unsigned char* p = st + (lane & 31) * KSTRIDE + (lane >> 5) * 16;
+#pragma unroll
+    for (int d0 = 0; d0 < 4; ++d0) kf[d0] = *(ATT_LAS const bf16x8*)(p + d0 * 32);
 }
 typedef short v4i16_t __attribute__((ext_vector_type(4)));
 __device__ __forceinline__ s16x4 vtr(ATT_LAS const unsigned char* p) { return __builtin_bit_cast(s16x4, __builtin_amdgcn_ds_read_tr16_b64_v4i16((ATT_LAS v4i16_t*)p)); }
@@ -498,12 +511,19 @@
     f32x16 o[2];
 #pragma unroll
     for (int r = 0; r < 16; ++r) { o[0][r] = 0.f; o[1][r] = 0.f; }
-    ATT_LAS const unsigned char* vb = vst + (4 * hi + ((lane & 15) >> 2)) * VSTRIDE + ((lane >> 4) & 1) * 32 + (lane & 3) * 8;
+    ATT_LAS const unsigned char* vb = vst + KSTAGE + (4 * hi + ((lane & 15) >> 2)) * VSTRIDE + ((lane >> 4) & 1) * 32 + (lane & 3) * 8;
     float c = 0.f;
-    for (int k0 = t0; k0 >= 0; k0 -= 32) {
-        bf16x8 kf[4]; load_frag4(kf, base + 384 + (size_t)(k0 + i) * NQKV, hi);
+    TileRegs tn;
+    load_tile(tn, [&](int r) { return base + 384 + (size_t)(t0 + r) * NQKV; }, [&](int r) { return base + 768 + (size_t)(t0 + r) * NQKV; }, lane);
+#pragma unroll 1
+    for (int k0 = t0; ; k0 -= 32) {
+        const TileRegs tc = tn;
+        const bool more = k0 >= 32;
+        if (more) { const int kn = k0 - 32; load_tile(tn, [&](int r) { return base + 384 + (size_t)(kn + r) * NQKV; }, [&](int r) { return base + 768 + (size_t)(kn + r) * NQKV; }, lane); }
         asm volatile("s_waitcnt lgkmcnt(0)" ::: "memory");
-        stage_v(vst, base + 768 + (size_t)(k0 + (lane >> 1)) * NQKV, lane);
+        stage_tile(vst, tc, lane);
+        asm volatile("s_waitcnt lgkmcnt(0)" ::: "memory");
+        bf16x8 kf[4]; read_kfrag(kf, vst, lane);
         f32x16 z = qk_tile(kf, qf);
         float w[16];
         const bool diag = (k0 == t0);
@@ -528,11 +548,12 @@
         bf16x8 pw[2]; pack_p(pw, p);
         asm volatile("s_waitcnt lgkmcnt(0)" ::: "memory");
         pv_lds(o, vb, pw);
-        if (__all(c < -150.0f)) break;
+        if (!more || __all(c < -150.0f)) break;
     }
     store_o(o, 1.0f, OC + (size_t)(b * S + t0 + i) * NOC + h * 64, hi);
 }
 
+__device__ __forceinline__ void dil_tile(int T, int& g, int& kt) { if (T < 5) { g = 2; kt = T; } else if (T < 13) { g = 1; kt = T - 5; } else { g = 0; kt = T - 13; } }
 __device__ __forceinline__ void dil_unit(int id, const bf16_t* QKV, bf16_t* OC, ATT_LAS const float* tbl, ATT_LAS unsigned char* vst, int lane) {
     const int b = id >> 9, hh = (id >> 8) & 1, blk = (id >> 4) & 15, res = id & 15, i = lane & 31, hi = lane >> 5;
     const int tb = 512 * blk + res, tq = tb + 16 * i;
@@ -540,58 +561,65 @@
     f32x16 o[2];
 #pragma unroll
     for (int r = 0; r < 16; ++r) { o[0][r] = 0.f; o[1][r] = 0.f; }
-    ATT_LAS const unsigned char* vb = vst + (4 * hi + ((lane & 15) >> 2)) * VSTRIDE + ((lane >> 4) & 1) * 32 + (lane & 3) * 8;
+    ATT_LAS const unsigned char* vb = vst + KSTAGE + (4 * hi + ((lane & 15) >> 2)) * VSTRIDE + ((lane >> 4) & 1) * 32 + (lane & 3) * 8;
     float m = NEG, zl = 0.f;
-    for (int g = 2; g >= 0; --g) {
-        const int sh = 2 * g, sq = 16 >> sh, head = 2 * g + hh, rg = tb & ((1 << sh) - 1), Jb = tb >> sh, ntile = (31 * sq + 129 + 31) >> 5;
-        bf16x8 qf[4]; load_frag4(qf, base + (size_t)tq * NQKV + 1152 + head * 64, hi);
+    bf16x8 qf[4]; TileRegs tn;
+#define DIL_LOAD(T_) do { int g_, kt_; dil_tile((T_), g_, kt_); const int sh_ = 2 * g_, hd_ = 2 * g_ + hh, rg_ = tb & ((1 << sh_) - 1), Jt_ = (tb >> sh_) - 128 + 32 * kt_, Jm_ = (S >> sh_) - 1; \
+        auto krow_ = [&](int r) { int J_ = Jt_ + r; J_ = J_ < 0 ? 0 : J_; J_ = J_ > Jm_ ? Jm_ : J_; return base + (size_t)(rg_ + (J_ << sh_)) * NQKV + 1536 + hd_ * 64; }; \
+        load_tile(tn, krow_, [&](int r) { return krow_(r) + 384; }, lane); } while (0)
+    DIL_LOAD(0);
+    int gprev = -1;
+#pragma unroll 1
+    for (int T = 0; T < 33; ++T) {
+        int g, kt; dil_tile(T, g, kt);
+        const int sh = 2 * g, sq = 16 >> sh, Jt0 = (tb >> sh) - 128 + 32 * kt;
+        if (g != gprev) { load_frag4(qf, base + (size_t)tq * NQKV + 1152 + (2 * g + hh) * 64, hi); gprev = g; }
+        const TileRegs tc = tn;
+        if (T + 1 < 33) DIL_LOAD(T + 1);
+        if (Jt0 + 31 < 0) continue;
         ATT_LAS const float* tb_g = tbl + (g * 2 + hh) * TBLN + 1;
-        for (int kt = 0; kt < ntile; ++kt) {
-            const int Jt0 = Jb - 128 + 32 * kt;
-            if (Jt0 + 31 < 0) continue;
-            { int J = Jt0 + i; J = J < 0 ? 0 : J; J = J > ((S >> sh) - 1) ? ((S >> sh) - 1) : J;
-              bf16x8 kf[4]; load_frag4(kf, base + (size_t)(rg + (J << sh)) * NQKV + 1536 + head * 64, hi);
-              int J2 = Jt0 + (lane >> 1); J2 = J2 < 0 ? 0 : J2; J2 = J2 > ((S >> sh) - 1) ? ((S >> sh) - 1) : J2;
-              asm volatile("s_waitcnt lgkmcnt(0)" ::: "memory");
-              stage_v(vst, base + (size_t)(rg + (J2 << sh)) * NQKV + 1920 + head * 64, lane);
-              f32x16 p = qk_tile(kf, qf);
-              const int c0 = sq * i + 128 - 32 * kt - 4 * hi;
-#pragma unroll
-              for (int r = 0; r < 16; ++r) { const int kk = (r & 3) + 8 * (r >> 2); int idx = c0 - kk; idx = idx < -1 ? -1 : idx; idx = idx > 129 ? 129 : idx;
-                  float bv = tb_g[idx]; if (Jt0 + 4 * hi + kk < 0) bv = NEG; p[r] += bv; }
-              softmax_step(p, m, zl, o);
-              bf16x8 pw[2]; pack_p(pw, p);
-              asm volatile("s_waitcnt lgkmcnt(0)" ::: "memory");
-              pv_lds(o, vb, pw); }
-        }
-    }
+        asm volatile("s_waitcnt lgkmcnt(0)" ::: "memory");
+        stage_tile(vst, tc, lane);
+        asm volatile("s_waitcnt lgkmcnt(0)" ::: "memory");
+        bf16x8 kf[4]; read_kfrag(kf, vst, lane);
+        f32x16 p = qk_tile(kf, qf);
+        const int c0 = sq * i + 128 - 32 * kt - 4 * hi;
+#pragma unroll
+        for (int r = 0; r < 16; ++r) { const int kk = (r & 3) + 8 * (r >> 2); int idx = c0 - kk; idx = idx < -1 ? -1 : idx; idx = idx > 129 ? 129 : idx;
+            float bv = tb_g[idx]; if (Jt0 + 4 * hi + kk < 0) bv = NEG; p[r] += bv; }
+        softmax_step(p, m, zl, o);
+        bf16x8 pw[2]; pack_p(pw, p);
+        asm volatile("s_waitcnt lgkmcnt(0)" ::: "memory");
+        pv_lds(o, vb, pw);
+    }
+#undef DIL_LOAD
     const float Z = zl + __shfl_xor(zl, 32);
     store_o(o, 1.0f / Z, OC + (size_t)(b * S + tq) * NOC + 384 + hh * 64, hi);
 }
 
-__device__ __forceinline__ void mem_unit(int id, const bf16_t* QKV, const bf16_t* MK, const bf16_t* MVT, bf16_t* OC, int lane) {
+__device__ __forceinline__ void mem_unit(int id, const bf16_t* QKV, const bf16_t* MK, const bf16_t* MV, bf16_t* OC, ATT_LAS unsigned char* vst, int lane) {
     const int b = id >> 10, head = (id >> 8) & 3, qt = id & 255, t0 = qt * 32, i = lane & 31, hi = lane >> 5;
     bf16x8 qf[4]; load_frag4(qf, QKV + (size_t)(b * S + t0 + i) * NQKV + 2304 + head * 64, hi);
     f32x16 o[2];
 #pragma unroll
     for (int r = 0; r < 16; ++r) { o[0][r] = 0.f; o[1][r] = 0.f; }
+    ATT_LAS const unsigned char* vb = vst + KSTAGE + (4 * hi + ((lane & 15) >> 2)) * VSTRIDE + ((lane >> 4) & 1) * 32 + (lane & 3) * 8;
     float m = NEG, zl = 0.f;
-    const bf16_t* vtb = MVT + ((size_t)(b * 4 + head) * 64 + i) * NMEM + 4 * hi;
+    const bf16_t* kb = MK + (size_t)(b * NMEM) * 256 + head * 64; const bf16_t* vbs = MV + (size_t)(b * NMEM) * 256 + head * 64;
+    TileRegs tn;
+    load_tile(tn, [&](int r) { return kb + (size_t)r * 256; }, [&](int r) { return vbs + (size_t)r * 256; }, lane);
+#pragma unroll 1
     for (int kt = 0; kt < 8; ++kt) {
-        bf16x8 kf[4]; load_frag4(kf, MK + (size_t)(b * NMEM + 32 * kt + i) * 256 + head * 64, hi);
-        u32x2 vlo[2][2], vhi[2][2];
-#pragma unroll
-        for (int s = 0; s < 2; ++s)
-#pragma unroll
-            for (int d0 = 0; d0 < 2; ++d0) { const bf16_t* vp = vtb + (size_t)d0 * 32 * NMEM + 32 * kt + 16 * s; vlo[s][d0] = *(const u32x2*)vp; vhi[s][d0] = *(const u32x2*)(vp + 8); }
+        const TileRegs tc = tn;
+        if (kt + 1 < 8) { const int mn = 32 * (kt + 1); load_tile(tn, [&](int r) { return kb + (size_t)(mn + r) * 256; }, [&](int r) { return vbs + (size_t)(mn + r) * 256; }, lane); }
+        asm volatile("s_waitcnt lgkmcnt(0)" ::: "memory");
+        stage_tile(vst, tc, lane);
+        asm volatile("s_waitcnt lgkmcnt(0)" ::: "memory");
+        bf16x8 kf[4]; read_kfrag(kf, vst, lane);
         f32x16 p = qk_tile(kf, qf);
         softmax_step(p, m, zl, o);
         bf16x8 pw[2]; pack_p(pw, p);
-#pragma unroll
-        for (int s = 0; s < 2; ++s)
-#pragma unroll
-            for (int d0 = 0; d0 < 2; ++d0) { const u32x4 w = {vlo[s][d0].x, vlo[s][d0].y, vhi[s][d0].x, vhi[s][d0].y};
-                o[d0] = __builtin_amdgcn_mfma_f32_32x32x16_bf16(__builtin_bit_cast(bf16x8, w), pw[s], o[d0], 0, 0, 0); }
+        pv_lds(o, vb, pw);
     }
     const float Z = zl + __shfl_xor(zl, 32);
     store_o(o, 1.0f / Z, OC + (size_t)(b * S + t0 + i) * NOC + 512 + head * 64, hi);
@@ -693,7 +721,7 @@
 }
 __device__ __forceinline__ void p0_transpose_item(const float* W, const float* gain, int K, int N, bf16_t* WT, int kind, LAS float* scr, int item, int lane) {
     const int nblk = N / 32, kb = item / nblk, nb = item % nblk, k0 = 64 * kb, n0 = 32 * nb;
-#pragma unroll 8
+#pragma unroll
     for (int i = 0; i < 32; ++i) { const int kk = 2 * i + (lane >> 5); const float g = gain ? gain[k0 + kk] : 1.0f; scr[kk * 33 + (lane & 31)] = W[(size_t)(k0 + kk) * N + n0 + (lane & 31)] * g; }
     LDS_WAIT(); asm volatile("" ::: "memory");
     const int c = lane & 7, r0 = dest_row(kind, n0);
@@ -719,47 +747,98 @@
     for (int j = 0; j < 4; ++j) o8[64 * j] = (unsigned long long)pk2(v[j].x, v[j].y) | ((unsigned long long)pk2(v[j].z, v[j].w) << 32);
     if (lane == 0) *rstd = 1.0f / sqrtf(s * (1.0f / D) + EPS);
 }
+#ifndef P0_REP_T
+#define P0_REP_T 0
+#endif
+#ifndef P0_REP_R
+#define P0_REP_R 0
+#endif
 struct WItem { const float* W; const float* gain; bf16_t* WT; int K, N, kind; };
 __device__ __forceinline__ void p0_prologue(Frame& F, const Ptrs& P) {
     unsigned char* ws = P.ws;
-    {
-        LAS float* sx = (LAS float*)(F.lds); LAS float* red = sx + 4 * D;
-        for (int r0 = 4 * F.vcu; r0 < MROWS; r0 += 4 * F.G) {
-            if (F.wave < 4) { float s = 0.f; const float* mr = P.mem + (size_t)(r0 + F.wave) * D;
-                for (int c = F.lane; c < D; c += 64) { const float v = mr[c]; s += v * v; sx[F.wave * D + c] = v * P.mem_norm[c]; }
-                s = wave_sum(s); if (F.lane == 0) red[F.wave] = 1.0f / sqrtf(s * (1.0f / D) + EPS); }
-            __syncthreads();
-            float a0 = 0.f, a1 = 0.f, a2 = 0.f, a3 = 0.f; const float* wp = P.w_mem_kv + F.tid;
-#pragma unroll 8
-            for (int k = 0; k < D; ++k) { const float w = wp[(size_t)k * 512]; a0 += sx[k] * w; a1 += sx[D + k] * w; a2 += sx[2 * D + k] * w; a3 += sx[3 * D + k] * w; }
-            float av[4] = {a0 * red[0], a1 * red[1], a2 * red[2], a3 * red[3]};
-            const int head = F.wave & 3, d = F.lane;
-#pragma unroll
-            for (int r = 0; r < 4; ++r) { const int row = r0 + r, b = row / NMEM, mi = row % NMEM;
-                if (F.wave < 4) { const float q = wave_sum(av[r] * av[r]); ((bf16_t*)(ws + WS_MK))[(size_t)row * 256 + head * 64 + d] = f2bf(av[r] / sqrtf(q * (1.0f / HD) + EPS) * P.x_k_gain[d]); }
-                else ((bf16_t*)(ws + WS_MVT))[((size_t)(b * 4 + head) * 64 + d) * NMEM + mi] = f2bf(av[r]); }
-            __syncthreads();
+    for (int u = F.vcu; u < 256; u += F.G) {
+        const int rg = u >> 3, hd = u & 7, head = hd & 3, r0 = rg * 32, kb = 128 * F.wave;
+        LAS float* sx = (LAS float*)(F.lds + F.wave * 16384);
+        LAS float* part = (LAS float*)(F.lds + F.wave * 16384);
+        const f32x4 gn = ((const GAS f32x4*)(P.mem_norm + kb))[F.lane & 31];
+        float sq[16];
+#pragma unroll
+        for (int j = 0; j < 16; ++j) { const int r = 2 * j + (F.lane >> 5); const f32x4 v = ((const GAS f32x4*)(P.mem + (size_t)(r0 + r) * D + kb))[F.lane & 31];
+            sq[j] = (v.x * v.x + v.y * v.y) + (v.z * v.z + v.w * v.w); *(LAS f32x4*)(sx + r * 128 + 4 * (F.lane & 31)) = v * gn; }
+#pragma unroll
+        for (int j = 0; j < 16; ++j) { float s = sq[j]; s += __shfl_xor(s, 1); s += __shfl_xor(s, 2); s += __shfl_xor(s, 4); s += __shfl_xor(s, 8); s += __shfl_xor(s, 16); sq[j] = s; }
+        LDS_WAIT(); asm volatile("" ::: "memory");
+        float av[32];
+#pragma unroll
+        for (int r = 0; r < 32; ++r) av[r] = 0.f;
+        const float* wp = P.w_mem_kv + (size_t)kb * 512 + hd * 64 + F.lane;
+#pragma unroll 4
+        for (int k = 0; k < 128; k += 4) { float w[4];
+#pragma unroll
+            for (int i = 0; i < 4; ++i) w[i] = wp[(size_t)(k + i) * 512];
+#pragma unroll
+            for (int r = 0; r < 32; ++r) { const f32x4 a = *(const LAS f32x4*)(sx + r * 128 + k); av[r] += (a.x * w[0] + a.y * w[1]) + (a.z * w[2] + a.w * w[3]); } }
+        LDS_WAIT(); asm volatile("" ::: "memory");
+#pragma unroll
+        for (int r = 0; r < 32; ++r) part[r * 64 + F.lane] = av[r];
+#pragma unroll
+        for (int j = 0; j < 16; ++j) if ((F.lane & 31) == 0) part[2048 + 2 * j + (F.lane >> 5)] = sq[j];
+        __syncthreads();
+        float fv[4], rs[4];
+#pragma unroll
+        for (int r = 0; r < 4; ++r) { const int row = 4 * F.wave + r; float s = 0.f, q = 0.f;
+#pragma unroll
+            for (int w8 = 0; w8 < 8; ++w8) { const LAS float* pp = (const LAS float*)(F.lds + w8 * 16384); s += pp[row * 64 + F.lane]; q += pp[2048 + row]; }
+            rs[r] = 1.0f / sqrtf(q * (1.0f / D) + EPS); fv[r] = s * rs[r]; }
+        const int row0 = r0 + 4 * F.wave, b = row0 / NMEM, mi = row0 % NMEM;
+        if (hd < 4) {
+#pragma unroll
+            for (int r = 0; r < 4; ++r) { const float q = wave_sum(fv[r] * fv[r]); ((bf16_t*)(ws + WS_MK))[(size_t)(row0 + r) * 256 + head * 64 + F.lane] = f2bf(fv[r] / sqrtf(q * (1.0f / HD) + EPS) * P.x_k_gain[F.lane]); }
+        } else {
+#pragma unroll
+            for (int r = 0; r < 4; ++r) ((bf16_t*)(ws + WS_MVT))[(size_t)(row0 + r) * 256 + head * 64 + F.lane] = f2bf(fv[r]);
         }
+        __syncthreads();
     }
     if (F.vcu == 0 && F.tid < 129) { float* BIAS = (float*)(ws + WS_BIAS);
         for (int g = 0; g < 3; ++g) for (int hh = 0; hh < 2; ++hh) BIAS[(g * 2 + hh) * 129 + F.tid] = P.rel_bias[T5B[g][F.tid] * 6 + g * 2 + hh] * LOG2E; }
-    LAS float* scr = (LAS float*)(F.lds + 32768 + F.wave * 12288);
+    LAS float* scr = (LAS float*)(F.lds + F.wave * 16384);
     const int gw = F.vcu * 8 + F.wave, NGW = F.G * 8;
     const WItem items[9] = {
         {P.ffn1_w_gu, P.ffn1_norm, (bf16_t*)(ws + WS_WGU1), D, NGU, 1}, {P.w_in, P.mix_norm, (bf16_t*)(ws + WS_WIN), D, INCOLS, 2}, {P.ffn2_w_gu, P.ffn2_norm, (bf16_t*)(ws + WS_WGU2), D, NGU, 1},
         {P.ffn1_w_down, nullptr, (bf16_t*)(ws + WS_WD1), FF, D, 0}, {P.ffn2_w_down, nullptr, (bf16_t*)(ws + WS_WD2), FF, D, 0}, {P.w_out, nullptr, (bf16_t*)(ws + WS_WOUT), D, D, 0},
         {P.w_br_sb, nullptr, (bf16_t*)(ws + WS_WSB), 384, D, 0}, {P.w_br_dil, nullptr, (bf16_t*)(ws + WS_WDIL), 128, D, 0}, {P.w_br_x, nullptr, (bf16_t*)(ws + WS_WX), 256, D, 0}};
+    for (int rpt_ = 0; rpt_ <= P0_REP_T; ++rpt_) {
     int itbase = 0;
 #pragma unroll
     for (int w = 0; w < 9; ++w) { const int n_it = (items[w].K / 64) * (items[w].N / 32);
         int first = (gw - itbase % NGW + NGW) % NGW;
         for (int it = first; it < n_it; it += NGW) p0_transpose_item(items[w].W, items[w].gain, items[w].K, items[w].N, items[w].WT, items[w].kind, scr, it, F.lane);
-        itbase += n_it; }
-    for (int m = gw; m < M; m += NGW) p0_row(P.x + (size_t)m * D, (bf16_t*)(ws + WS_XB) + (size_t)m * D, (float*)(ws + WS_RSTD0) + m, F.lane);
-}
-
+        itbase += n_it; } }
+    for (int rpr_ = 0; rpr_ <= P0_REP_R; ++rpr_)
+    for (int m = gw; m < M; m += 2 * NGW) { const int m2 = m + NGW;
+        const GAS f32x4* x0 = (const GAS f32x4*)(P.x + (size_t)m * D) + F.lane; const GAS f32x4* x1 = (const GAS f32x4*)(P.x + (size_t)(m2 < M ? m2 : m) * D) + F.lane;
+        f32x4 v0[4], v1[4]; float s0 = 0.f, s1 = 0.f;
+#pragma unroll
+        for (int j = 0; j < 4; ++j) { v0[j] = x0[64 * j]; v1[j] = x1[64 * j]; }
+#pragma unroll
+        for (int j = 0; j < 4; ++j) { s0 += (v0[j].x * v0[j].x + v0[j].y * v0[j].y) + (v0[j].z * v0[j].z + v0[j].w * v0[j].w); s1 += (v1[j].x * v1[j].x + v1[j].y * v1[j].y) + (v1[j].z * v1[j].z + v1[j].w * v1[j].w); }
+        s0 = wave_sum(s0); s1 = wave_sum(s1);
+        GAS unsigned long long* o0 = (GAS unsigned long long*)((bf16_t*)(ws + WS_XB) + (size_t)m * D) + F.lane;
+#pragma unroll
+        for (int j = 0; j < 4; ++j) o0[64 * j] = (unsigned long long)pk2(v0[j].x, v0[j].y) | ((unsigned long long)pk2(v0[j].z, v0[j].w) << 32);
+        if (F.lane == 0) ((float*)(ws + WS_RSTD0))[m] = 1.0f / sqrtf(s0 * (1.0f / D) + EPS);
+        if (m2 < M) { GAS unsigned long long* o1 = (GAS unsigned long long*)((bf16_t*)(ws + WS_XB) + (size_t)m2 * D) + F.lane;
+#pragma unroll
+            for (int j = 0; j < 4; ++j) o1[64 * j] = (unsigned long long)pk2(v1[j].x, v1[j].y) | ((unsigned long long)pk2(v1[j].z, v1[j].w) << 32);
+            if (F.lane == 0) ((float*)(ws + WS_RSTD0))[m2] = 1.0f / sqrtf(s1 * (1.0f / D) + EPS); } }
+}
+
+#ifndef REP_MASK
+#define REP_MASK 0x0
+#endif
 constexpr int NPHASE = 9;
-struct Args { Ptrs P; int ph_lo, ph_hi, use_bar, pad; };
+struct Args { Ptrs P; int ph_lo, ph_hi, use_bar, rep; };
 __global__ void __launch_bounds__(512, 2) mega_fwd(Args args) {
     extern __shared__ __attribute__((aligned(16))) unsigned char lds[];
     Frame F;
@@ -781,33 +860,33 @@
     float *MACC = (float*)(ws + WS_BIG), *SS1 = (float*)(ws + WS_SS1), *SS2 = (float*)(ws + WS_SS2), *RSTD0 = (float*)(ws + WS_RSTD0);
     const int cblk = (int)blockIdx.x;
 
-    if (IN(0)) { p0_prologue(F, P); } SEAM(0);
-    if (IN(1)) { pg8::Gemm g{XB, (const bf16_t*)(ws + WS_WGU1), M, NGU, D, D}; pg8::StaticOrder So; So.init(M, NGU, F.G, cblk);
+    _Pragma("unroll") for (int rp_ = 0; rp_ <= ((REP_MASK >> 0) & 1); ++rp_) if (IN(0)) { if (rp_) xcd_barrier(bar); p0_prologue(F, P); } SEAM(0);
+    _Pragma("unroll") for (int rp_ = 0; rp_ <= ((REP_MASK >> 1) & 1); ++rp_) if (IN(1)) { if (rp_) xcd_barrier(bar); pg8::Gemm g{XB, (const bf16_t*)(ws + WS_WGU1), M, NGU, D, D}; pg8::StaticOrder So; So.init(M, NGU, F.G, cblk);
         pg8::EpiFfnUp E{H, RSTD0, nullptr}; pg8::gemm_phase(F.lds, g, So, E, F.wave); } SEAM(1);
-    if (IN(2)) { pg8::Gemm g{H, (const bf16_t*)(ws + WS_WD1), M, D, FF, FF}; pg8::StaticOrder So; So.init(M, D, F.G, cblk);
+    _Pragma("unroll") for (int rp_ = 0; rp_ <= ((REP_MASK >> 2) & 1); ++rp_) if (IN(2)) { if (rp_) xcd_barrier(bar); pg8::Gemm g{H, (const bf16_t*)(ws + WS_WD1), M, D, FF, FF}; pg8::StaticOrder So; So.init(M, D, F.G, cblk);
         pg8::EpiRes E{P.x, P.out, XB, SS1, 0.5f}; pg8::gemm_phase(F.lds, g, So, E, F.wave); } SEAM(2);
-    if (IN(3)) { pg8::Gemm g{XB, (const bf16_t*)(ws + WS_WIN), M, INCOLS, D, D}; pg8::StaticOrder So; So.init(M, INCOLS, F.G, cblk);
+    _Pragma("unroll") for (int rp_ = 0; rp_ <= ((REP_MASK >> 3) & 1); ++rp_) if (IN(3)) { if (rp_) xcd_barrier(bar); pg8::Gemm g{XB, (const bf16_t*)(ws + WS_WIN), M, INCOLS, D, D}; pg8::StaticOrder So; So.init(M, INCOLS, F.G, cblk);
         pg8::EpiWin E{QKV, G, SS1, P.dil_q_gain, P.dil_k_gain, P.x_q_gain}; pg8::gemm_phase(F.lds, g, So, E, F.wave); } SEAM(3);
-    if (IN(4)) {
+    _Pragma("unroll") for (int rp_ = 0; rp_ <= ((REP_MASK >> 4) & 1); ++rp_) if (IN(4)) { if (rp_) xcd_barrier(bar);
         LAS float* tbl = (LAS float*)(F.lds + att::LDS_TBL); const float* BIAS = (const float*)(ws + WS_BIAS);
         for (int e = F.tid; e < 6 * att::TBLN; e += 512) { const int t = e / att::TBLN, s = e % att::TBLN; tbl[e] = (s >= 1 && s <= 129) ? BIAS[t * 129 + s - 1] : att::NEG; }
         __syncthreads();
-        LAS unsigned char* vst = F.lds + att::LDS_VST + F.wave * att::VSTAGE;
+        LAS unsigned char* vst = F.lds + att::LDS_VST + F.wave * att::WSTAGE;
         const int gw = F.vcu * 8 + F.wave, NGW = F.G * 8;
         for (int id = gw; id < 2048; id += NGW) att::dil_unit(id, QKV, OC, tbl, vst, F.lane);
-        for (int id = gw; id < 4096; id += NGW) att::mem_unit(id, QKV, (const bf16_t*)(ws + WS_MK), (const bf16_t*)(ws + WS_MVT), OC, F.lane);
+        for (int id = gw; id < 4096; id += NGW) att::mem_unit(id, QKV, (const bf16_t*)(ws + WS_MK), (const bf16_t*)(ws + WS_MVT), OC, vst, F.lane);
         for (int id = gw; id < 6144; id += NGW) att::sb_unit(id, QKV, OC, vst, F.lane);
         asm volatile("s_waitcnt vmcnt(0) lgkmcnt(0)" ::: "memory"); __syncthreads();
     } SEAM(4);
-    if (IN(5)) { pg8::StaticOrder So; So.init(M, D, F.G, cblk);
+    _Pragma("unroll") for (int rp_ = 0; rp_ <= ((REP_MASK >> 5) & 1); ++rp_) if (IN(5)) { if (rp_) xcd_barrier(bar); pg8::StaticOrder So; So.init(M, D, F.G, cblk);
         { pg8::Gemm g{OC, (const bf16_t*)(ws + WS_WSB), M, D, 384, NOC}; pg8::EpiBranch<0> E{G, MACC}; pg8::gemm_phase(F.lds, g, So, E, F.wave); }
         { pg8::Gemm g{OC + 384, (const bf16_t*)(ws + WS_WDIL), M, D, 128, NOC}; pg8::EpiBranch<1> E{G, MACC}; pg8::gemm_phase(F.lds, g, So, E, F.wave); }
         { pg8::Gemm g{OC + 512, (const bf16_t*)(ws + WS_WX), M, D, 256, NOC}; pg8::EpiBranch<2> E{G, MACC}; pg8::gemm_phase(F.lds, g, So, E, F.wave); } } SEAM(5);
-    if (IN(6)) { pg8::Gemm g{G, (const bf16_t*)(ws + WS_WOUT), M, D, D, NGATE}; pg8::StaticOrder So; So.init(M, D, F.G, cblk);
+    _Pragma("unroll") for (int rp_ = 0; rp_ <= ((REP_MASK >> 6) & 1); ++rp_) if (IN(6)) { if (rp_) xcd_barrier(bar); pg8::Gemm g{G, (const bf16_t*)(ws + WS_WOUT), M, D, D, NGATE}; pg8::StaticOrder So; So.init(M, D, F.G, cblk);
         pg8::EpiRes E{P.out, P.out, XB, SS2, 1.0f}; pg8::gemm_phase(F.lds, g, So, E, F.wave); } SEAM(6);
-    if (IN(7)) { pg8::Gemm g{XB, (const bf16_t*)(ws + WS_WGU2), M, NGU, D, D}; pg8::StaticOrder So; So.init(M, NGU, F.G, cblk);
+    _Pragma("unroll") for (int rp_ = 0; rp_ <= ((REP_MASK >> 7) & 1); ++rp_) if (IN(7)) { if (rp_) xcd_barrier(bar); pg8::Gemm g{XB, (const bf16_t*)(ws + WS_WGU2), M, NGU, D, D}; pg8::StaticOrder So; So.init(M, NGU, F.G, cblk);
         pg8::EpiFfnUp E{H, nullptr, SS2}; pg8::gemm_phase(F.lds, g, So, E, F.wave); } SEAM(7);
-    if (IN(8)) { pg8::Gemm g{H, (const bf16_t*)(ws + WS_WD2), M, D, FF, FF}; pg8::StaticOrder So; So.init(M, D, F.G, cblk);
+    _Pragma("unroll") for (int rp_ = 0; rp_ <= ((REP_MASK >> 8) & 1); ++rp_) if (IN(8)) { if (rp_) xcd_barrier(bar); pg8::Gemm g{H, (const bf16_t*)(ws + WS_WD2), M, D, FF, FF}; pg8::StaticOrder So; So.init(M, D, F.G, cblk);
         pg8::EpiRes E{P.out, P.out, nullptr, nullptr, 0.5f}; pg8::gemm_phase(F.lds, g, So, E, F.wave); }
 #undef IN
 #undef SEAM
```

Result: faster. 1.997 ms (-3.5%).
